# Optimization experiments

Measured on AMD Instinct MI355X. Metric: run time of the kernel, lower is better.

The kernel has to match this reference:

```python
"""One layer of a chunk-causal hybrid streaming-encoder trunk (Hymba-style parallel head groups).

Inputs:  x   (BATCH, SEQ, D_MODEL) float32 residual stream
         mem (BATCH, N_MEM, D_MODEL) float32 fixed memory tokens
         per-layer parameters stacked on a leading DEPTH axis.
Output:  (BATCH, SEQ, D_MODEL) float32.

Per layer:
  h  = RMSNorm(x)
  [fox_q|fox_k|fox_v|fox_f|hg_q|hg_f|hg_i|hg_g] = h @ W_in   (single combined input projection)
  A  = forgetting attention (FoX) over 8 heads of 64 (per-frame causal, cumulative log-forget bias)
  B  = HGRN2 gated linear recurrence, 4 heads, state 128x128, chunkwise over CHUNK frames
  x += concat(A, B) @ W_out
  x += CrossAttn(RMSNorm(x), RMSNorm(mem))       (4 heads)
  x += relu(RMSNorm(x) @ W1)^2 @ W2                (squared-ReLU MLP, d_ff = 4 D)
Final RMSNorm.
"""
import math
import jax, jax.numpy as jnp
from jax import lax
import numpy as np

D_MODEL = 1024
BATCH = 4
SEQ = 4096
DEPTH = 1

CHUNK = 64
Q_BLOCK = 128
N_MEM = 256
MIX_WIDTH = D_MODEL
FOX_WIDTH = MIX_WIDTH // 2
HGRN_WIDTH = MIX_WIDTH - FOX_WIDTH
FOX_HEAD_DIM = 64
FOX_HEADS = FOX_WIDTH // FOX_HEAD_DIM
HGRN_KEY_DIM = 128
HGRN_HEADS = HGRN_WIDTH // HGRN_KEY_DIM
HGRN_VAL_DIM = HGRN_WIDTH // HGRN_HEADS
X_HEADS = 4
X_HEAD_DIM = D_MODEL // X_HEADS
D_FF = 4 * D_MODEL
EPS = 1e-6
SPLITS = (FOX_WIDTH, FOX_WIDTH, FOX_WIDTH, FOX_HEADS, HGRN_WIDTH, HGRN_WIDTH, HGRN_WIDTH, HGRN_WIDTH)
IN_COLS = sum(SPLITS)


def rmsnorm(x, g):
    xf = x.astype(jnp.float32)
    y = xf * lax.rsqrt(jnp.mean(xf * xf, axis=-1, keepdims=True) + EPS)
    return (y * g.astype(jnp.float32)).astype(x.dtype)


def fox_attention(q, k, v, log_f):
    """q,k,v: (B,H,S,Dh); log_f: (B,H,S) float32. Per-frame causal softmax attention with
    logit[t,s] += F[t] - F[s], F = cumsum(log f). Swept in Q_BLOCK-query blocks."""
    b_, h_, s_, d_ = q.shape
    nb = s_ // Q_BLOCK
    scale = 1.0 / math.sqrt(d_)
    F = jnp.cumsum(log_f, axis=-1)
    qb = q.reshape(b_, h_, nb, Q_BLOCK, d_).transpose(2, 0, 1, 3, 4)
    Fb = F.reshape(b_, h_, nb, Q_BLOCK).transpose(2, 0, 1, 3)
    pos = jnp.arange(s_, dtype=jnp.int32).reshape(nb, Q_BLOCK)
    key_pos = jnp.arange(s_, dtype=jnp.int32)

    def block(args):
        qi, Fi, pi = args
        s = jnp.einsum('bhqd,bhkd->bhqk', qi, k).astype(jnp.float32) * scale
        s = s + Fi[..., None] - F[:, :, None, :]
        mask = pi[:, None] >= key_pos[None, :]
        s = jnp.where(mask, s, -jnp.inf)
        p = jax.nn.softmax(s, axis=-1)
        return jnp.einsum('bhqk,bhkd->bhqd', p.astype(v.dtype), v)

    out = lax.map(block, (qb, Fb, pos))
    return out.transpose(1, 2, 0, 3, 4).reshape(b_, h_, s_, d_)


def hgrn2_chunkwise(q, f_logit, i, lb):
    """q, f_logit: (B,S,H*dk); i: (B,S,H*dv); lb: (H*dk,) lower bound in (0,1).
    f = lb + (1-lb) sigmoid(f_logit); k = 1 - f; S_t = diag(f_t) S_{t-1} + k_t i_t^T; o_t = S_t^T silu(q_t).
    Returns (B,S,H,dv) float32."""
    b_, s_, _ = q.shape
    n_c = s_ // CHUNK

    def heads(t, d):
        return t.astype(jnp.float32).reshape(b_, n_c, CHUNK, HGRN_HEADS, d).transpose(1, 0, 3, 2, 4)

    lbh = lb.astype(jnp.float32).reshape(HGRN_HEADS, 1, HGRN_KEY_DIM)
    f = lbh + (1.0 - lbh) * jax.nn.sigmoid(heads(f_logit, HGRN_KEY_DIM))
    kk = 1.0 - f
    g = jnp.log(f)
    qq = jax.nn.silu(heads(q, HGRN_KEY_DIM))
    ii = heads(i, HGRN_VAL_DIM)
    causal = jnp.tril(jnp.ones((CHUNK, CHUNK), dtype=bool))

    def step(state, inp):
        qc, kc, ic, gc = inp
        bcum = jnp.cumsum(gc, axis=2)
        diff = bcum[:, :, :, None, :] - bcum[:, :, None, :, :]
        decay = jnp.exp(jnp.where(causal[:, :, None], diff, -jnp.inf))
        attn = jnp.einsum('bhtd,bhsd,bhtsd->bhts', qc, kc, decay)
        intra = jnp.einsum('bhts,bhsv->bhtv', attn, ic)
        inter = jnp.einsum('bhtd,bhdv->bhtv', qc * jnp.exp(bcum), state)
        b_last = bcum[:, :, -1]
        k_dec = kc * jnp.exp(b_last[:, :, None, :] - bcum)
        new_state = jnp.exp(b_last)[..., None] * state + jnp.einsum('bhsd,bhsv->bhdv', k_dec, ic)
        return new_state, intra + inter

    s0 = jnp.zeros((b_, HGRN_HEADS, HGRN_KEY_DIM, HGRN_VAL_DIM), jnp.float32)
    _, outs = lax.scan(step, s0, (qq, kk, ii, g))
    return outs.transpose(1, 0, 3, 2, 4).reshape(b_, s_, HGRN_HEADS, HGRN_VAL_DIM)


def memory_cross_attention(h, mem_n, w_q, w_kv, w_o):
    b_, s_, _ = h.shape
    m_ = mem_n.shape[1]
    q = (h @ w_q).reshape(b_, s_, X_HEADS, X_HEAD_DIM)
    kv = mem_n @ w_kv
    k, v = jnp.split(kv, 2, axis=-1)
    k = k.reshape(b_, m_, X_HEADS, X_HEAD_DIM)
    v = v.reshape(b_, m_, X_HEADS, X_HEAD_DIM)
    s = jnp.einsum('bshd,bmhd->bhsm', q, k).astype(jnp.float32) / math.sqrt(X_HEAD_DIM)
    p = jax.nn.softmax(s, axis=-1)
    o = jnp.einsum('bhsm,bmhd->bshd', p.astype(v.dtype), v).reshape(b_, s_, D_MODEL)
    return o @ w_o


def setup_inputs(seed: int = 0) -> dict:
    key = jax.random.key(seed)
    ks = jax.random.split(key, 20)
    nrm = lambda k, shape, s: jax.random.normal(k, shape, jnp.float32) * s
    gain = lambda k, shape: 1.0 + 0.02 * jax.random.normal(k, shape, jnp.float32)
    return {
        "x": nrm(ks[0], (BATCH, SEQ, D_MODEL), 1.0),
        "mem": nrm(ks[1], (BATCH, N_MEM, D_MODEL), 1.0),
        "norm_mix_g": gain(ks[2], (DEPTH, D_MODEL)),
        "w_in": nrm(ks[3], (DEPTH, D_MODEL, IN_COLS), D_MODEL ** -0.5),
        "fox_f_bias": 1.0 + 0.1 * jax.random.normal(ks[4], (DEPTH, FOX_HEADS), jnp.float32),
        "hgrn_lb_logits": nrm(ks[5], (DEPTH + 1, HGRN_WIDTH), 0.1),
        "hgrn_norm_g": gain(ks[6], (DEPTH, HGRN_VAL_DIM)),
        "w_out": nrm(ks[7], (DEPTH, MIX_WIDTH, D_MODEL), MIX_WIDTH ** -0.5),
        "norm_x_g": gain(ks[8], (DEPTH, D_MODEL)),
        "norm_mem_g": gain(ks[9], (DEPTH, D_MODEL)),
        "w_xq": nrm(ks[10], (DEPTH, D_MODEL, D_MODEL), D_MODEL ** -0.5),
        "w_xkv": nrm(ks[11], (DEPTH, D_MODEL, 2 * D_MODEL), D_MODEL ** -0.5),
        "w_xo": nrm(ks[12], (DEPTH, D_MODEL, D_MODEL), D_MODEL ** -0.5),
        "norm_ff_g": gain(ks[13], (DEPTH, D_MODEL)),
        "w1": nrm(ks[14], (DEPTH, D_MODEL, D_FF), D_MODEL ** -0.5),
        "w2": nrm(ks[15], (DEPTH, D_FF, D_MODEL), D_FF ** -0.5),
        "final_norm_g": gain(ks[16], (D_MODEL,)),
    }


def reference(x, mem, norm_mix_g, w_in, fox_f_bias, hgrn_lb_logits, hgrn_norm_g, w_out,
              norm_x_g, norm_mem_g, w_xq, w_xkv, w_xo, norm_ff_g, w1, w2, final_norm_g):
    b_, s_, _ = x.shape
    lbs = jnp.cumsum(jax.nn.softmax(hgrn_lb_logits.astype(jnp.float32), axis=0), axis=0)
    split_idx = list(np.cumsum(SPLITS)[:-1])
    h = x
    for l in range(DEPTH):
        hn = rmsnorm(h, norm_mix_g[l])
        proj = hn @ w_in[l]
        fq, fk, fv, ff, gq, gf, gi, gg = jnp.split(proj, split_idx, axis=-1)
        to_heads = lambda t: t.reshape(b_, s_, FOX_HEADS, FOX_HEAD_DIM).transpose(0, 2, 1, 3)
        log_f = jax.nn.log_sigmoid((ff + fox_f_bias[l]).astype(jnp.float32)).transpose(0, 2, 1)
        fox_out = fox_attention(to_heads(fq), to_heads(fk), to_heads(fv), log_f)
        fox_out = fox_out.transpose(0, 2, 1, 3).reshape(b_, s_, FOX_WIDTH)
        rec = hgrn2_chunkwise(gq, gf, gi, lbs[l])
        rec = rmsnorm(rec, hgrn_norm_g[l]) * jax.nn.silu(
            gg.astype(jnp.float32).reshape(b_, s_, HGRN_HEADS, HGRN_VAL_DIM))
        rec = rec.reshape(b_, s_, HGRN_WIDTH).astype(h.dtype)
        h = h + jnp.concatenate([fox_out, rec], axis=-1) @ w_out[l]
        mem_n = rmsnorm(mem, norm_mem_g[l])
        h = h + memory_cross_attention(rmsnorm(h, norm_x_g[l]), mem_n, w_xq[l], w_xkv[l], w_xo[l])
        u = rmsnorm(h, norm_ff_g[l]) @ w1[l]
        h = h + jnp.square(jax.nn.relu(u)) @ w2[l]
    return rmsnorm(h, final_norm_g)
```

## Files before the change

kernel.hip:

```cpp
#include <hip/hip_runtime.h>
#include <hip/hip_bf16.h>
#include <cstdio>
#include <cstdint>
#include <cmath>
namespace pg8 {
#define PG8_LAS __attribute__((address_space(3)))
typedef unsigned short bf16_t;
typedef short bf16x8 __attribute__((ext_vector_type(8)));
typedef float f32x4 __attribute__((ext_vector_type(4)));
typedef unsigned u32x4 __attribute__((ext_vector_type(4)));
constexpr int BM = 256, BK = 64, HALF = 128, HTB = HALF * BK * 2  , STAGE_BYTES = 8 * HTB, NXCD = 8, WGM = 8;

__host__ __device__ __forceinline__ int lds_byte(int r, int c) { const int st = (r >> 4) * 2 + (c >> 5), rr = r & 15, cc = c & 31, ob = rr * 64 + cc * 2; return st * 1024 + (ob ^ (((ob >> 9) & 1) << 5)); }
__host__ __device__ __forceinline__ void stage_rc(int b, int& R, int& C) { const int st = b / 1024, sb = b % 1024, swz = sb ^ (((sb >> 9) & 1) << 5); R = (st >> 1) * 16 + swz / 64; C = (st & 1) * 32 + (swz % 64) / 2; }
__host__ __device__ __forceinline__ int perm32(int rho) { const int n = rho >> 4, i = rho & 15; return 8 * (i >> 2) + 4 * n + (i & 3); }

struct Unit { int pm, pn; };
struct Gemm { const bf16_t* A; const bf16_t* Bt; int K; int ld; };

struct StaticOrder {
    int nM, nN, nwg, G, c, pmb; size_t bstride;
    __host__ __device__ void init(int M, int N, int G_, int c_, int pmb_ = 0, size_t bstride_ = 0) { nM = M / BM; nN = N / BM; nwg = nM * nN; G = G_; c = c_; pmb = pmb_; bstride = bstride_; }
    __host__ __device__ bool next(int i, Unit& u) const {
        if (c < 0) return false;
        const long L = (long)i * G + c; if (L >= nwg) return false;
        int wgid = (int)L; { const int q = nwg / NXCD, r = nwg % NXCD, xcd = wgid % NXCD, off = wgid / NXCD; wgid = (xcd < r ? xcd * (q + 1) : r * (q + 1) + (xcd - r) * q) + off; }
        const int nig = WGM * nN, gid = wgid / nig, fm = gid * WGM, gsz = (nM - fm) < WGM ? (nM - fm) : WGM;
        u.pm = fm + ((wgid % nig) % gsz); u.pn = (wgid % nig) / gsz; return true;
    }
    __device__ __forceinline__ size_t a_off(const Unit& u, size_t tstep) const { return (size_t)u.pm * tstep; }
    __device__ __forceinline__ size_t b_off(const Unit& u, size_t tstep) const { return (size_t)u.pn * tstep + (pmb ? (size_t)(u.pm / pmb) * bstride : (size_t)0); }
    __device__ __forceinline__ void a_ready(const Unit&) const {}
    __device__ __forceinline__ void done(const Unit&) const {}
};
struct SmallOrder {
    int mode, L;
    __device__ __forceinline__ bool next(int i, Unit& u) const { if (i != 0 || L < 0 || L >= 64) return false; u.pm = L >> 2; u.pn = L & 3; return true; }
    __device__ __forceinline__ size_t a_off(const Unit& u, size_t tstep) const { return mode == 0 ? (size_t)(u.pm >> 2) * tstep + (size_t)(u.pm & 3) * 512 : (size_t)(u.pm & 3) * tstep + (size_t)u.pn * 512; }
    __device__ __forceinline__ size_t b_off(const Unit& u, size_t tstep) const { return mode == 0 ? (size_t)u.pn * tstep + (size_t)(u.pm & 3) * 512 : (size_t)(u.pm >> 2) * tstep + (size_t)u.pn * 512; }
    __device__ __forceinline__ void a_ready(const Unit&) const {}
    __device__ __forceinline__ void done(const Unit&) const {}
};

__device__ __forceinline__ unsigned cvt_pk_bf16(float lo, float hi) { unsigned r; asm volatile("v_cvt_pk_bf16_f32 %0, %1, %2" : "=v"(r) : "v"(lo), "v"(hi)); return r; }
__device__ __forceinline__ u32x4 pack8(const f32x4 v0, const f32x4 v1) { u32x4 w; w.x = cvt_pk_bf16(v0[0], v0[1]); w.y = cvt_pk_bf16(v0[2], v0[3]); w.z = cvt_pk_bf16(v1[0], v1[1]); w.w = cvt_pk_bf16(v1[2], v1[3]); return w; }
__device__ __forceinline__ float silu_f(float x) { return x * __builtin_amdgcn_rcpf(1.0f + __expf(-x)); }
__device__ __forceinline__ float row_rstd(const float* ss, int row) {
    const f32x4* p = (const f32x4*)(ss + (size_t)row * 16); const f32x4 a = p[0], b = p[1], c = p[2], d = p[3];
    const float s = ((a[0] + a[1]) + (a[2] + a[3])) + ((b[0] + b[1]) + (b[2] + b[3])) + ((c[0] + c[1]) + (c[2] + c[3])) + ((d[0] + d[1]) + (d[2] + d[3]));
    return 1.0f / sqrtf(s * (1.0f / 1024.0f) + 1e-6f);
}

struct EpiBf16 {
    static constexpr bool PERM = true, AFTER_DRAIN = false;
    bf16_t* O; int ldc; int split_cols; size_t split_stride; float scale;
    __device__ __forceinline__ void operator()(const f32x4 (&acc)[2][2][4][2], const Unit& u, int wr, int wc, int fr, int fq) const {
        const int row0 = u.pm * BM + wr * 64 + fr; int colt = u.pn * BM; bf16_t* base = O;
        if (split_cols) { const int t = colt / split_cols; base += (size_t)t * split_stride; colt -= t * split_cols; }
        const int col0 = colt + wc * 32 + 8 * fq;
#pragma unroll
        for (int ai = 0; ai < 2; ++ai)
#pragma unroll
            for (int m = 0; m < 4; ++m) { bf16_t* rowp = base + (size_t)(row0 + ai * HALF + m * 16) * ldc + col0;
#pragma unroll
                for (int bj = 0; bj < 2; ++bj) *(u32x4*)(rowp + bj * HALF) = pack8(acc[ai][bj][m][0] * scale, acc[ai][bj][m][1] * scale); }
    }
};

struct EpiIn {
    static constexpr bool PERM = true, AFTER_DRAIN = false;
    bf16_t* Ob; size_t ostride; float* G; const float* lbl; float qscale;
    __device__ __forceinline__ void operator()(const f32x4 (&acc)[2][2][4][2], const Unit& u, int wr, int wc, int fr, int fq) const {
        const int grp = u.pn >> 1, row0 = u.pm * BM + wr * 64 + fr, col0 = (u.pn & 1) * BM + wc * 32 + 8 * fq;
        if (grp == 4) {
            float lb[2][8];
#pragma unroll
            for (int bj = 0; bj < 2; ++bj)
#pragma unroll
                for (int e = 0; e < 8; ++e) { const int c = col0 + bj * HALF + e; lb[bj][e] = 1.0f / (1.0f + expf(lbl[512 + c] - lbl[c])); }
#pragma unroll
            for (int ai = 0; ai < 2; ++ai)
#pragma unroll
                for (int m = 0; m < 4; ++m) { float* rowp = G + (size_t)(row0 + ai * HALF + m * 16) * 512 + col0;
#pragma unroll
                    for (int bj = 0; bj < 2; ++bj) { f32x4 o[2];
#pragma unroll
                        for (int n = 0; n < 2; ++n)
#pragma unroll
                            for (int e = 0; e < 4; ++e) { const float x = acc[ai][bj][m][n][e], sg = 1.0f / (1.0f + expf(-x)), l = lb[bj][n * 4 + e]; o[n][e] = logf(l + (1.0f - l) * sg); }
                        *(f32x4*)(rowp + bj * HALF) = o[0]; *(f32x4*)(rowp + bj * HALF + 4) = o[1]; } }
            return;
        }
        bf16_t* base = Ob + (size_t)(grp < 4 ? grp : grp - 1) * ostride; const bool act = (grp == 3 || grp == 6); const float sc = (grp == 0) ? qscale : 1.0f;
#pragma unroll
        for (int ai = 0; ai < 2; ++ai)
#pragma unroll
            for (int m = 0; m < 4; ++m) { bf16_t* rowp = base + (size_t)(row0 + ai * HALF + m * 16) * 512 + col0;
#pragma unroll
                for (int bj = 0; bj < 2; ++bj) { f32x4 v0 = acc[ai][bj][m][0], v1 = acc[ai][bj][m][1];
                    if (act) {
#pragma unroll
                        for (int e = 0; e < 4; ++e) { v0[e] = silu_f(v0[e]); v1[e] = silu_f(v1[e]); } }
                    *(u32x4*)(rowp + bj * HALF) = pack8(v0 * sc, v1 * sc); } }
    }
};

struct EpiRes {
    static constexpr bool PERM = true, AFTER_DRAIN = false;
    const float* base; float* out; bf16_t* xb; float* ss;
    __device__ __forceinline__ void operator()(const f32x4 (&acc)[2][2][4][2], const Unit& u, int wr, int wc, int fr, int fq) const {
        const int row0 = u.pm * BM + wr * 64 + fr, col0 = u.pn * BM + wc * 32 + 8 * fq;
#pragma unroll
        for (int ai = 0; ai < 2; ++ai)
#pragma unroll
            for (int m = 0; m < 4; ++m) { const int row = row0 + ai * HALF + m * 16; const size_t off = (size_t)row * 1024 + col0; float q = 0.f;
#pragma unroll
                for (int bj = 0; bj < 2; ++bj) { const f32x4 b0 = *(const f32x4*)(base + off + bj * HALF), b1 = *(const f32x4*)(base + off + bj * HALF + 4);
                    const f32x4 v0 = acc[ai][bj][m][0] + b0, v1 = acc[ai][bj][m][1] + b1;
                    *(f32x4*)(out + off + bj * HALF) = v0; *(f32x4*)(out + off + bj * HALF + 4) = v1;
                    if (xb) *(u32x4*)(xb + off + bj * HALF) = pack8(v0, v1);
                    q += ((v0[0] * v0[0] + v0[1] * v0[1]) + (v0[2] * v0[2] + v0[3] * v0[3])) + ((v1[0] * v1[0] + v1[1] * v1[1]) + (v1[2] * v1[2] + v1[3] * v1[3])); }
                q += __shfl_xor(q, 16); q += __shfl_xor(q, 32);
                if (fq == 0) ss[(size_t)row * 16 + u.pn * 4 + wc] = q; }
    }
};

struct EpiRelu2 {
    static constexpr bool PERM = true, AFTER_DRAIN = false;
    bf16_t* O; const float* ss;
    __device__ __forceinline__ void operator()(const f32x4 (&acc)[2][2][4][2], const Unit& u, int wr, int wc, int fr, int fq) const {
        const int row0 = u.pm * BM + wr * 64 + fr, col0 = u.pn * BM + wc * 32 + 8 * fq;
#pragma unroll
        for (int ai = 0; ai < 2; ++ai)
#pragma unroll
            for (int m = 0; m < 4; ++m) { const int row = row0 + ai * HALF + m * 16; const float rs = row_rstd(ss, row); bf16_t* rowp = O + (size_t)row * 4096 + col0;
#pragma unroll
                for (int bj = 0; bj < 2; ++bj) { f32x4 v0 = acc[ai][bj][m][0] * rs, v1 = acc[ai][bj][m][1] * rs;
#pragma unroll
                    for (int e = 0; e < 4; ++e) { const float a = fmaxf(v0[e], 0.f), b = fmaxf(v1[e], 0.f); v0[e] = a * a; v1[e] = b * b; }
                    *(u32x4*)(rowp + bj * HALF) = pack8(v0, v1); } }
    }
};

struct EpiSoftmax {
    static constexpr bool PERM = true, AFTER_DRAIN = true;
    bf16_t* O; const float* ss;
    __device__ __forceinline__ void fused(f32x4 (&acc)[2][2][4][2], const Unit& u, int wr, int wc, int fr, int fq, PG8_LAS unsigned char* lds, int wid, int lane) const {
        typedef float f32x2v __attribute__((ext_vector_type(2)));
        PG8_LAS f32x2v* P = (PG8_LAS f32x2v*)lds;
        const int row0 = u.pm * BM + wr * 64 + fr, col0 = u.pn * BM + wc * 32 + 8 * fq;
        float mw[2][4];
#pragma unroll
        for (int ai = 0; ai < 2; ++ai)
#pragma unroll
            for (int m = 0; m < 4; ++m) { const float rs = row_rstd(ss, row0 + ai * HALF + m * 16); float mx = -INFINITY;
#pragma unroll
                for (int bj = 0; bj < 2; ++bj)
#pragma unroll
                    for (int n = 0; n < 2; ++n) { acc[ai][bj][m][n] = acc[ai][bj][m][n] * rs; const f32x4 x = acc[ai][bj][m][n]; mx = fmaxf(mx, fmaxf(fmaxf(x[0], x[1]), fmaxf(x[2], x[3]))); }
                mx = fmaxf(mx, __shfl_xor(mx, 16)); mx = fmaxf(mx, __shfl_xor(mx, 32)); float s = 0.f;
#pragma unroll
                for (int bj = 0; bj < 2; ++bj)
#pragma unroll
                    for (int n = 0; n < 2; ++n) { f32x4 x = acc[ai][bj][m][n];
#pragma unroll
                        for (int e = 0; e < 4; ++e) { x[e] = __builtin_amdgcn_exp2f(x[e] - mx); s += x[e]; }
                        acc[ai][bj][m][n] = x; }
                s += __shfl_xor(s, 16); s += __shfl_xor(s, 32);
                mw[ai][m] = mx;
                if (fq == 0) P[(ai * HALF + wr * 64 + m * 16 + fr) * 4 + wc] = (f32x2v){mx, s}; }
        asm volatile("s_waitcnt lgkmcnt(0)" ::: "memory"); __builtin_amdgcn_s_barrier(); asm volatile("" ::: "memory");
#pragma unroll
        for (int ai = 0; ai < 2; ++ai)
#pragma unroll
            for (int m = 0; m < 4; ++m) { const int r = ai * HALF + wr * 64 + m * 16 + fr;
                const f32x2v a = P[r * 4 + 0], b = P[r * 4 + 1], c = P[r * 4 + 2], d = P[r * 4 + 3];
                const float M = fmaxf(fmaxf(a.x, b.x), fmaxf(c.x, d.x));
                const float tot = (a.y * __builtin_amdgcn_exp2f(a.x - M) + b.y * __builtin_amdgcn_exp2f(b.x - M)) + (c.y * __builtin_amdgcn_exp2f(c.x - M) + d.y * __builtin_amdgcn_exp2f(d.x - M));
                const float f = __builtin_amdgcn_exp2f(mw[ai][m] - M) / tot;
                bf16_t* rowp = O + (size_t)(row0 + ai * HALF + m * 16) * 1024 + col0;
#pragma unroll
                for (int bj = 0; bj < 2; ++bj) *(u32x4*)(rowp + bj * HALF) = pack8(acc[ai][bj][m][0] * f, acc[ai][bj][m][1] * f); }
        asm volatile("s_waitcnt lgkmcnt(0)" ::: "memory"); __builtin_amdgcn_s_barrier(); asm volatile("" ::: "memory");
    }
};

template <class Epi, class Sched, bool ALIGN_EPI = false, bool SP2 = false>
__device__ __forceinline__ void gemm_phase(PG8_LAS unsigned char* lds, const Gemm g, const Sched& S, const Epi& E) {
    const int tid = threadIdx.x, wid = __builtin_amdgcn_readfirstlane(tid >> 6), lane = tid & 63, wr = wid >> 2, wc = wid & 3, fr = lane & 15, fq = lane >> 4;
    const int K = g.K, nt = K / BK, LD = g.ld;
    unsigned voffA[2], voffB[2];
#pragma unroll
    for (int i = 0; i < 2; ++i) { int R, C; stage_rc(tid * 16 + i * 8192, R, C); const int Rb = Epi::PERM ? ((R & ~31) + perm32(R & 31)) : R;
        voffA[i] = (unsigned)(R * LD + C) * 2u; voffB[i] = (unsigned)(Rb * LD + C) * 2u; }
    const size_t kstep = (size_t)(BK * 2);
    const size_t hstep = (size_t)HALF * LD * 2;
    const size_t tstep = 2 * hstep;
    const unsigned ldsw = (unsigned)wid * 1024u;
    const int aoff = lds_byte(wr * 64 + fr, fq * 8), boff = lds_byte(wc * 32 + fr, fq * 8);
#define PG8_SA(b, h) (((b) * 2 + (h)) * HTB)
#define PG8_SB(b, h) ((4 + (b) * 2 + (h)) * HTB)
#define PG8_STAGE(bufoff, gbase, voff) do { _Pragma("unroll") for (int _i = 0; _i < 2; ++_i) \
        __builtin_amdgcn_global_load_lds((const unsigned*)((const char*)(gbase) + (voff)[_i]), (PG8_LAS unsigned*)(lds + (bufoff) + ldsw + _i * 8192), 16, 0, 0); } while (0)
#define PG8_LDA(dst, b, h) do { _Pragma("unroll") for (int m = 0; m < 4; ++m) _Pragma("unroll") for (int k = 0; k < 2; ++k) dst[m][k] = *(const PG8_LAS bf16x8*)(lds + PG8_SA(b, h) + aoff + m * 2048 + k * 1024); } while (0)
#define PG8_LDB(dst, b, h) do { _Pragma("unroll") for (int n = 0; n < 2; ++n) _Pragma("unroll") for (int k = 0; k < 2; ++k) dst[n][k] = *(const PG8_LAS bf16x8*)(lds + PG8_SB(b, h) + boff + n * 2048 + k * 1024); } while (0)
#define PG8_MMA(ai, bj, At, Bt) do { __builtin_amdgcn_s_setprio(1); _Pragma("unroll") for (int m = 0; m < 4; ++m) _Pragma("unroll") for (int n = 0; n < 2; ++n) _Pragma("unroll") for (int k = 0; k < 2; ++k) \
        acc[ai][bj][m][n] = __builtin_amdgcn_mfma_f32_16x16x32_bf16(Bt[n][k], At[m][k], acc[ai][bj][m][n], 0, 0, 0); __builtin_amdgcn_s_setprio(0); } while (0)
#define PG8_WAIT_V(n) asm volatile("s_waitcnt vmcnt(" #n ")" ::: "memory")
#define PG8_WAIT_L(n) asm volatile("s_waitcnt lgkmcnt(" #n ")" ::: "memory")
#define PG8_BAR __builtin_amdgcn_s_barrier()
#define PG8_SCHED __builtin_amdgcn_sched_barrier(0)
    Unit cur, nxt; int ui = 0;
    if (!S.next(0, cur)) return;
    f32x4 acc[2][2][4][2];
#pragma unroll
    for (int a = 0; a < 2; ++a)
#pragma unroll
        for (int b = 0; b < 2; ++b)
#pragma unroll
            for (int m = 0; m < 4; ++m)
#pragma unroll
                for (int n = 0; n < 2; ++n) acc[a][b][m][n] = (f32x4){0.f, 0.f, 0.f, 0.f};
    bf16x8 At[4][2], B0[2][2], B1[2][2];
    const char* cA = (const char*)g.A + S.a_off(cur, tstep); const char* cB = (const char*)g.Bt + S.b_off(cur, tstep);
    S.a_ready(cur);
    if constexpr (SP2) {
        PG8_STAGE(PG8_SB(0, 0), cB, voffB); PG8_STAGE(PG8_SB(0, 1), cB + hstep, voffB); PG8_STAGE(PG8_SA(0, 0), cA, voffA); PG8_STAGE(PG8_SA(0, 1), cA + hstep, voffA);
        if (wr == 1) PG8_BAR;
        PG8_WAIT_V(2); PG8_BAR;
        PG8_STAGE(PG8_SB(1, 0), cB + kstep, voffB); PG8_STAGE(PG8_SA(1, 0), cA + kstep, voffA); PG8_STAGE(PG8_SB(1, 1), cB + hstep + kstep, voffB);
        PG8_WAIT_V(6); PG8_BAR;
    } else {
        PG8_STAGE(PG8_SB(0, 0), cB, voffB); PG8_STAGE(PG8_SA(0, 0), cA, voffA); PG8_STAGE(PG8_SB(0, 1), cB + hstep, voffB); PG8_STAGE(PG8_SA(0, 1), cA + hstep, voffA);
        if (wr == 1) PG8_BAR;
        PG8_WAIT_V(4); PG8_BAR;
        PG8_STAGE(PG8_SB(1, 0), cB + kstep, voffB); PG8_STAGE(PG8_SA(1, 0), cA + kstep, voffA); PG8_STAGE(PG8_SB(1, 1), cB + hstep + kstep, voffB);
        PG8_WAIT_V(6); PG8_BAR;
    }
    for (;;) {
        const bool has_next = S.next(ui + 1, nxt);
        const char* nA = has_next ? (const char*)g.A + S.a_off(nxt, tstep) : cA; const char* nB = has_next ? (const char*)g.Bt + S.b_off(nxt, tstep) : cB;
        for (int t = 0; t < nt; t += 2) {
            const bool last = (t == nt - 2);
            const char* a1 = cA + (size_t)(t + 1) * kstep;
            const char* a2 = last ? nA : cA + (size_t)(t + 2) * kstep; const char* b2 = last ? nB : cB + (size_t)(t + 2) * kstep;
            const char* a3 = a2 + kstep; const char* b3 = b2 + kstep;
            if (last && has_next) S.a_ready(nxt);
            if constexpr (SP2) {
            PG8_LDB(B0, 0, 0); PG8_LDB(B1, 0, 1); PG8_SCHED; PG8_LDA(At, 0, 0); PG8_STAGE(PG8_SA(1, 1), a1 + hstep, voffA);
            PG8_WAIT_V(8); PG8_WAIT_L(0); PG8_BAR; PG8_MMA(0, 0, At, B0); PG8_MMA(0, 1, At, B1); PG8_BAR; PG8_SCHED;
            PG8_LDA(At, 0, 1); PG8_STAGE(PG8_SB(0, 0), b2, voffB); PG8_STAGE(PG8_SB(0, 1), b2 + hstep, voffB); PG8_STAGE(PG8_SA(0, 0), a2, voffA);
            PG8_WAIT_V(8); PG8_WAIT_L(0); PG8_BAR; PG8_MMA(1, 0, At, B0); PG8_MMA(1, 1, At, B1); PG8_BAR; PG8_SCHED;
            PG8_LDB(B0, 1, 0); PG8_LDB(B1, 1, 1); PG8_SCHED; PG8_LDA(At, 1, 0); PG8_STAGE(PG8_SA(0, 1), a2 + hstep, voffA);
            PG8_WAIT_V(8); PG8_WAIT_L(0); PG8_BAR; PG8_MMA(0, 0, At, B0); PG8_MMA(0, 1, At, B1); PG8_BAR; PG8_SCHED;
            PG8_LDA(At, 1, 1); PG8_STAGE(PG8_SB(1, 0), b3, voffB); PG8_STAGE(PG8_SB(1, 1), b3 + hstep, voffB); PG8_STAGE(PG8_SA(1, 0), a3, voffA);
            PG8_WAIT_V(8); PG8_WAIT_L(0); PG8_BAR; PG8_MMA(1, 0, At, B0); PG8_MMA(1, 1, At, B1); PG8_BAR; PG8_SCHED;
            } else {
            PG8_LDB(B0, 0, 0); PG8_SCHED; PG8_LDA(At, 0, 0); PG8_STAGE(PG8_SA(1, 1), a1 + hstep, voffA);
            PG8_WAIT_L(8); PG8_BAR; PG8_WAIT_L(0); PG8_MMA(0, 0, At, B0); PG8_BAR; PG8_SCHED;
            PG8_LDB(B1, 0, 1); PG8_STAGE(PG8_SB(0, 0), b2, voffB);
            PG8_BAR; PG8_WAIT_L(0); PG8_MMA(0, 1, At, B1); PG8_BAR;
            PG8_LDA(At, 0, 1); PG8_STAGE(PG8_SA(0, 0), a2, voffA);
            PG8_BAR; PG8_WAIT_L(0); PG8_MMA(1, 0, At, B0); PG8_BAR; PG8_SCHED;
            PG8_STAGE(PG8_SB(0, 1), b2 + hstep, voffB);
            PG8_WAIT_V(6); PG8_BAR; PG8_MMA(1, 1, At, B1); PG8_BAR;
            PG8_LDB(B0, 1, 0); PG8_SCHED; PG8_LDA(At, 1, 0); PG8_STAGE(PG8_SA(0, 1), a2 + hstep, voffA);
            PG8_WAIT_L(8); PG8_BAR; PG8_WAIT_L(0); PG8_MMA(0, 0, At, B0); PG8_BAR; PG8_SCHED;
            PG8_LDB(B1, 1, 1); PG8_STAGE(PG8_SB(1, 0), b3, voffB);
            PG8_BAR; PG8_WAIT_L(0); PG8_MMA(0, 1, At, B1); PG8_BAR;
            PG8_LDA(At, 1, 1); PG8_STAGE(PG8_SA(1, 0), a3, voffA);
            PG8_BAR; PG8_WAIT_L(0); PG8_MMA(1, 0, At, B0); PG8_BAR; PG8_SCHED;
            PG8_STAGE(PG8_SB(1, 1), b3 + hstep, voffB);
            PG8_WAIT_V(6); PG8_BAR; PG8_MMA(1, 1, At, B1); PG8_BAR;
            }
        }
        if constexpr (ALIGN_EPI) { if (wr == 0) PG8_BAR; }
        if constexpr (!Epi::AFTER_DRAIN) { E(acc, cur, wr, wc, fr, fq); S.done(cur); }
        if (!has_next) break;
#pragma unroll
        for (int a = 0; a < 2; ++a)
#pragma unroll
            for (int b = 0; b < 2; ++b)
#pragma unroll
                for (int m = 0; m < 4; ++m)
#pragma unroll
                    for (int n = 0; n < 2; ++n) acc[a][b][m][n] = (f32x4){0.f, 0.f, 0.f, 0.f};
        cur = nxt; cA = nA; cB = nB; ++ui;
        if constexpr (ALIGN_EPI) { if (wr == 1) PG8_BAR; }
    }
    PG8_WAIT_V(0);
    if constexpr (!ALIGN_EPI) { if (wr == 0) PG8_BAR; }
    PG8_BAR;
    if constexpr (Epi::AFTER_DRAIN) { E.fused(acc, cur, wr, wc, fr, fq, lds, wid, lane); S.done(cur); }
#undef PG8_SA
#undef PG8_SB
#undef PG8_STAGE
#undef PG8_LDA
#undef PG8_LDB
#undef PG8_MMA
#undef PG8_WAIT_V
#undef PG8_WAIT_L
#undef PG8_BAR
#undef PG8_SCHED
}
}

#ifndef PG8_SP2
#define PG8_SP2 true
#endif
#ifndef PG8_ALIGN
#define PG8_ALIGN true
#endif
namespace attn_body {
using bf16=__hip_bfloat16;
using bf16x8=__attribute__((ext_vector_type(8)))short;
using s16x4=__attribute__((ext_vector_type(4)))short;
using f32x16=__attribute__((ext_vector_type(16)))float;
using u32x4=__attribute__((ext_vector_type(4)))unsigned;
using f32x4v=__attribute__((ext_vector_type(4)))float;
constexpr int BATCH=4,NHEAD=8,SEQ=4096,D=64,DM=NHEAD*D,DMO=1024;
constexpr int NW=8,QBLK=32,QB=QBLK*NW,KVBLK=64,NQB=SEQ/QB;
constexpr int ATTN_PITCH=DM, ATTN_UNIT_ROWS=QB;
__device__ __forceinline__ int crow(int r,int hi){return (r&3)+8*(r>>2)+4*hi;}
#define SBAR() __builtin_amdgcn_sched_barrier(0)
__device__ __forceinline__ void cmask(f32x16&p0,f32x16&p1,int jb,int qrel,int hi){
  const float NEG=-INFINITY; int kb=64*jb+4*hi;
  #pragma unroll
  for(int r=0;r<16;++r){int kv=kb+(r&3)+8*(r>>2); if(kv>qrel)p0[r]=NEG; if(kv+32>qrel)p1[r]=NEG;}
}

constexpr int NSLOT=3, SLOTB=8192;
constexpr int LDS_K=0, LDS_V=NSLOT*SLOTB, LDS_WS=2*NSLOT*SLOTB, LDS_OST=LDS_WS+NW*64*4, LDS_F=LDS_OST+NW*4096, LDS_BYTES=LDS_F+SEQ*4;
constexpr float C2=0.125f*1.4426950408889634f;
__device__ __forceinline__ void glds16(const void*gsrc,unsigned lds_dst){unsigned keep;
  asm volatile("s_mov_b32 %0, m0\n\ts_mov_b32 m0, %2\n\ts_nop 0\n\tglobal_load_lds_dwordx4 %1, off\n\ts_mov_b32 m0, %0":"=&s"(keep):"v"(gsrc),"s"(lds_dst):"memory");}
__device__ __forceinline__ float max3f(float a,float b,float c){float r;asm("v_max3_f32 %0, %1, %2, %3":"=v"(r):"v"(a),"v"(b),"v"(c));return r;}
__device__ __forceinline__ float max2f(float a,float b){float r;asm("v_max_f32_e32 %0, %1, %2":"=v"(r):"v"(a),"v"(b));return r;}
__device__ __forceinline__ float fadd_s(float a,float b){float r;asm("v_add_f32_e32 %0, %1, %2":"=v"(r):"v"(a),"v"(b));return r;}
__device__ __forceinline__ float fsub_s(float a,float b){float r;asm("v_sub_f32_e32 %0, %1, %2":"=v"(r):"v"(a),"v"(b));return r;}
typedef float f32x2_t __attribute__((ext_vector_type(2))); typedef __bf16 bf16x2_t __attribute__((ext_vector_type(2)));
__device__ __forceinline__ unsigned cvtpk_s(float lo,float hi){f32x2_t v={lo,hi};bf16x2_t b=__builtin_convertvector(v,bf16x2_t);return __builtin_bit_cast(unsigned,b);}
#define WAIT_BAR(N) asm volatile("s_waitcnt vmcnt(" #N ") lgkmcnt(0)\n\ts_barrier":::"memory")

__device__ __forceinline__ void qkt(f32x16&p0,f32x16&p1,const char*Kslot,const bf16x8*qr,int r32,int hi){
  const char*kb=Kslot+hi*1024+r32*16;
  #pragma unroll
  for(int d0=0;d0<4;++d0){
    const bf16x8 b0=*reinterpret_cast<const bf16x8*>(kb+d0*2048);
    const bf16x8 b1=*reinterpret_cast<const bf16x8*>(kb+d0*2048+512);
    {p0=__builtin_amdgcn_mfma_f32_32x32x16_bf16(b0,qr[d0],p0,0,0,0);p1=__builtin_amdgcn_mfma_f32_32x32x16_bf16(b1,qr[d0],p1,0,0,0);}}
}
typedef __attribute__((address_space(3))) const char* lds_cptr;
typedef short v4i16_t __attribute__((ext_vector_type(4)));
__device__ __forceinline__ void kload8(bf16x8*kf,lds_cptr kp){
  kf[0]=*(const __attribute__((address_space(3))) bf16x8*)(kp);      kf[1]=*(const __attribute__((address_space(3))) bf16x8*)(kp+512);
  kf[2]=*(const __attribute__((address_space(3))) bf16x8*)(kp+2048); kf[3]=*(const __attribute__((address_space(3))) bf16x8*)(kp+2560);
  kf[4]=*(const __attribute__((address_space(3))) bf16x8*)(kp+4096); kf[5]=*(const __attribute__((address_space(3))) bf16x8*)(kp+4608);
  kf[6]=*(const __attribute__((address_space(3))) bf16x8*)(kp+6144); kf[7]=*(const __attribute__((address_space(3))) bf16x8*)(kp+6656);
}
__device__ __forceinline__ void kload2(bf16x8*kf,lds_cptr kp,int j){ kf[2*j]=*(const __attribute__((address_space(3))) bf16x8*)(kp+j*2048); kf[2*j+1]=*(const __attribute__((address_space(3))) bf16x8*)(kp+j*2048+512); }
__device__ __forceinline__ s16x4 vtr(lds_cptr p){ return __builtin_bit_cast(s16x4,__builtin_amdgcn_ds_read_tr16_b64_v4i16((__attribute__((address_space(3))) v4i16_t*)p)); }
__device__ __forceinline__ float rowmax(const f32x16&p0,const f32x16&p1){
  float a=max3f(p0[0],p0[1],p1[0]),b=max3f(p0[2],p0[3],p1[1]);a=max3f(a,p1[2],p1[3]);
  #pragma unroll
  for(int r=4;r<16;r+=4){a=max3f(a,p0[r],p0[r+1]);b=max3f(b,p0[r+2],p0[r+3]);a=max3f(a,p1[r],p1[r+1]);b=max3f(b,p1[r+2],p1[r+3]);}
  const float m=max2f(a,b);
  auto rr=__builtin_amdgcn_permlane32_swap(__float_as_uint(m),__float_as_uint(m),false,false);
  return max2f(__uint_as_float(rr[0]),__uint_as_float(rr[1]));
}
__device__ __forceinline__ void pv(f32x16*o,int vb,bf16x8 pa0,bf16x8 pa1,bf16x8 pa2,bf16x8 pa3){
  #pragma unroll
  for(int d0=0;d0<2;++d0){s16x4 lo[4],hi[4];
    #pragma unroll
    for(int ks=0;ks<4;++ks){
      asm volatile("ds_read_b64_tr_b16 %0,%1 offset:%c2":"=&v"(lo[ks]):"v"(vb),"i"(d0*4096+ks*1024):"memory");
      asm volatile("ds_read_b64_tr_b16 %0,%1 offset:%c2":"=&v"(hi[ks]):"v"(vb),"i"(d0*4096+ks*1024+512):"memory");}
    asm volatile("s_waitcnt lgkmcnt(0)":::"memory");SBAR();
    #define PK(k) (bf16x8){lo[k][0],lo[k][1],lo[k][2],lo[k][3],hi[k][0],hi[k][1],hi[k][2],hi[k][3]}
    o[d0]=__builtin_amdgcn_mfma_f32_32x32x16_bf16(pa0,PK(0),o[d0],0,0,0);
    o[d0]=__builtin_amdgcn_mfma_f32_32x32x16_bf16(pa1,PK(1),o[d0],0,0,0);
    o[d0]=__builtin_amdgcn_mfma_f32_32x32x16_bf16(pa2,PK(2),o[d0],0,0,0);
    o[d0]=__builtin_amdgcn_mfma_f32_32x32x16_bf16(pa3,PK(3),o[d0],0,0,0);
    #undef PK
  }
}

#ifndef ATTN_STORE16
#define ATTN_STORE16(p,v) (*(u32x4*)(p)=(v))
#endif
template<int THRL> __device__ __forceinline__ void attn_unit(int b,int h,int qb,const bf16*Q,const bf16*__restrict__ K,const bf16*__restrict__ V,bf16*O,const float*__restrict__ Fp,char*shm){
  const int tid=threadIdx.x,lane=tid&63,r32=lane&31,hi=lane>>5; const int wid=__builtin_amdgcn_readfirstlane(tid>>6);
  const long rowbase=(long)b*SEQ; const int q0=qb*QB;
  const bf16*Qw=Q+(rowbase+q0+wid*QBLK)*DM+h*D;
  const bf16*Kh=K+rowbase*DM+h*D,*Vh=V+rowbase*DM+h*D;
  const unsigned lds0=(unsigned)(uintptr_t)shm;
  float*wsf=(float*)(shm+LDS_WS)+wid*64;
  const bf16*ksrc=Kh+(long)lane*DM+wid*8;
  const bf16*vsrc=Vh+(long)(16*(wid&3)+(lane>>2))*DM+(wid>>2)*32+(lane&3)*8;
  const unsigned kdst=lds0+LDS_K+wid*1024, vdst=lds0+LDS_V+wid*1024;
  #define DMA_K(t,slot) glds16(ksrc+(long)(t)*KVBLK*DM,(unsigned)__builtin_amdgcn_readfirstlane(kdst+(slot)))
  #define DMA_V(t,slot) glds16(vsrc+(long)(t)*KVBLK*DM,(unsigned)__builtin_amdgcn_readfirstlane(vdst+(slot)))
  const int vb0=(int)(lds0+LDS_V)+((lane>>4)&1)*32+(lane&3)*8+(4*hi+((lane&15)>>2))*64;
  const char*Kbase=shm+LDS_K; bf16x8 kf[8];
  const lds_cptr shm3=(lds_cptr)shm; const lds_cptr kp0=shm3+LDS_K+hi*1024+r32*16; const lds_cptr vp0=shm3+LDS_V+((lane>>4)&1)*32+(lane&3)*8+(4*hi+((lane&15)>>2))*64;
  const int NT=(q0+QB)/KVBLK;
  { const float*Fg=Fp+((long)b*NHEAD+h)*SEQ; float*Fl=(float*)(shm+LDS_F);
    for(int i=tid*4;i<q0+QB;i+=NW*64*4)*(f32x4v*)(Fl+i)=*(const f32x4v*)(Fg+i); }
  const lds_cptr fl3=shm3+LDS_F+hi*16;
  DMA_K(0,0);DMA_V(0,0);DMA_K(1,SLOTB);
  bf16x8 qr[4];
  #pragma unroll
  for(int d0=0;d0<4;++d0)qr[d0]=*reinterpret_cast<const bf16x8*>(&Qw[(long)r32*DM+d0*16+hi*8]);
  float mhat=0.f,l_reg=0.f,aq=0.f,fqv=0.f;f32x16 o[2];o[0]=f32x16{};o[1]=f32x16{};
  const int qrel=wid*QBLK+r32;
  #define CMASK(P0,P1,t) do{int jb_=(t)-(NT-4); if(jb_>=0)cmask(P0,P1,jb_,qrel,hi);}while(0)
  bool resc=false;
  #define START(P0,P1) do{ const float rm=rowmax(P0,P1); resc=false; \
    { const float dl=rm; mhat=fadd_s(mhat,dl); \
      _Pragma("unroll") for(int r=0;r<16;++r){P0[r]=fsub_s(P0[r],dl);P1[r]=fsub_s(P1[r],dl);} \
      aq=fqv-mhat; } \
    _Pragma("unroll") for(int r=0;r<16;++r)P0[r]=__builtin_amdgcn_exp2f(P0[r]); }while(0)
  #define RESC() do{ if(resc){ asm volatile("s_waitcnt lgkmcnt(0)":::"memory"); \
      _Pragma("unroll") for(int d_=0;d_<2;++d_) _Pragma("unroll") for(int r=0;r<16;++r)o[d_][r]*=wsf[crow(r,hi)]; } }while(0)
  f32x16 pA0,pA1,pB0,pB1;
  #define BLD(X0,X1,tt) do{ const lds_cptr fp_=fl3+(tt)*256; _Pragma("unroll") for(int j_=0;j_<4;++j_){ const f32x4v a_=*(const __attribute__((address_space(3))) f32x4v*)(fp_+j_*32); const f32x4v b_=*(const __attribute__((address_space(3))) f32x4v*)(fp_+j_*32+128); \
      X0[4*j_]=a_[0];X0[4*j_+1]=a_[1];X0[4*j_+2]=a_[2];X0[4*j_+3]=a_[3]; X1[4*j_]=b_[0];X1[4*j_+1]=b_[1];X1[4*j_+2]=b_[2];X1[4*j_+3]=b_[3]; } }while(0)
  #define BSUB(X0,X1) do{ _Pragma("unroll") for(int r_=0;r_<16;++r_){X0[r_]=aq-X0[r_];X1[r_]=aq-X1[r_];} }while(0)
  int sl_prev=0,sl_cur=0,sl_next=SLOTB;
  #define ROT() do{sl_prev=sl_cur;sl_cur=sl_next;sl_next=(sl_next==(NSLOT-1)*SLOTB)?0:sl_next+SLOTB;}while(0)
  DMA_K(2,2*SLOTB);
  WAIT_BAR(3);
  fqv=*(const __attribute__((address_space(3))) float*)(shm3+LDS_F+(q0+wid*QBLK+r32)*4); aq=fqv;
  BLD(pA0,pA1,0); BSUB(pA0,pA1);
  qkt(pA0,pA1,Kbase,qr,r32,hi);asm volatile("s_nop 15\n\ts_nop 7":"+v"(pA0),"+v"(pA1));CMASK(pA0,pA1,0);
  START(pA0,pA1);
  _Pragma("unroll") for(int r=0;r<16;++r)pA1[r]=__builtin_amdgcn_exp2f(pA1[r]);
  BLD(pB0,pB1,1); BSUB(pB0,pB1);
  WAIT_BAR(0);
  DMA_K(3,0);DMA_V(1,SLOTB);
  ROT();
  kload8(kf,kp0+sl_cur);
  WAIT_BAR(2);
  s16x4 vlo[8],vhi[8]; u32x4 pw0,pw1,pw2,pw3;
  #define PKW(P,B) cvtpk_s(P[B],P[B+1])
  #define PAF(k) __builtin_bit_cast(bf16x8,pw##k)
  #define VFR(i) (bf16x8){vlo[i][0],vlo[i][1],vlo[i][2],vlo[i][3],vhi[i][0],vhi[i][1],vhi[i][2],vhi[i][3]}
  #define PIN(x) asm volatile("":"+v"(x))
  #define MX3(a,b,c) __builtin_fmaxf(__builtin_fmaxf((a),(b)),(c))
  #define GAPA(MF,A0,A1,A2,A3,W0,W1,PW) do{ MF; sacc+=A0; sacc+=A1; sacc+=A2; sacc+=A3; PIN(sacc); W0; W1; PIN(PW); SBAR(); }while(0)
  #define EX(v) __builtin_amdgcn_exp2f(v)
  #define GAPB(MF,X,B) do{ MF; X[B]=EX(X[B]); X[B+1]=EX(X[B+1]); X[B+2]=EX(X[B+2]); X[B+3]=EX(X[B+3]); PIN(X); SBAR(); }while(0)
  #define VRD(i) do{ vlo[i]=vtr(vp_+(((i)>>2)*4096+((i)&3)*1024)); vhi[i]=vtr(vp_+(((i)>>2)*4096+((i)&3)*1024+512)); }while(0)
  #define KRD(G,j) do{ if(G){ kload2(kf,kp0+sl_next,j); SBAR(); } }while(0)
  #define STEP(C0,C1,P0,P1,t,GK,GV,GL) do{ SBAR(); \
    const lds_cptr vp_=vp0+sl_prev; \
    VRD(0); SBAR(); float sacc=(P0[0]+P0[1]); \
    GAPA(C0=__builtin_amdgcn_mfma_f32_32x32x16_bf16(kf[0],qr[0],C0,0,0,0), P0[2],P0[3],P0[4],P0[5],     pw0[0]=PKW(P0,0), pw0[1]=PKW(P0,2), pw0); \
    VRD(4); SBAR(); GAPA(C1=__builtin_amdgcn_mfma_f32_32x32x16_bf16(kf[1],qr[0],C1,0,0,0), P0[6],P0[7],P0[8],P0[9],     pw0[2]=PKW(P0,4), pw0[3]=PKW(P0,6), pw0); \
    VRD(1); SBAR(); GAPA(C0=__builtin_amdgcn_mfma_f32_32x32x16_bf16(kf[2],qr[1],C0,0,0,0),   P0[10],P0[11],P0[12],P0[13], pw1[0]=PKW(P0,8), pw1[1]=PKW(P0,10), pw1); \
    VRD(5); SBAR(); GAPA(C1=__builtin_amdgcn_mfma_f32_32x32x16_bf16(kf[3],qr[1],C1,0,0,0),   P0[14],P0[15],P1[0],P1[1],   pw1[2]=PKW(P0,12),pw1[3]=PKW(P0,14), pw1); \
    VRD(2); SBAR(); GAPA(C0=__builtin_amdgcn_mfma_f32_32x32x16_bf16(kf[4],qr[2],C0,0,0,0),   P1[2],P1[3],P1[4],P1[5],     pw2[0]=PKW(P1,0), pw2[1]=PKW(P1,2), pw2); \
    VRD(6); SBAR(); GAPA(C1=__builtin_amdgcn_mfma_f32_32x32x16_bf16(kf[5],qr[2],C1,0,0,0),   P1[6],P1[7],P1[8],P1[9],     pw2[2]=PKW(P1,4), pw2[3]=PKW(P1,6), pw2); \
    VRD(3); SBAR(); GAPA(C0=__builtin_amdgcn_mfma_f32_32x32x16_bf16(kf[6],qr[3],C0,0,0,0),   P1[10],P1[11],P1[12],P1[13], pw3[0]=PKW(P1,8), pw3[1]=PKW(P1,10), pw3); \
    VRD(7); SBAR(); GAPA(C1=__builtin_amdgcn_mfma_f32_32x32x16_bf16(kf[7],qr[3],C1,0,0,0),   P1[14],P1[15],0.f,0.f,       pw3[2]=PKW(P1,12),pw3[3]=PKW(P1,14), pw3); \
    l_reg+=sacc; \
    if(GK){DMA_K((t)+3,sl_cur);} if(GV){DMA_V((t)+1,sl_next);} \
    CMASK(C0,C1,t); \
    { float a=MX3(C0[0],C0[1],C1[0]),b=MX3(C0[2],C0[3],C1[1]); a=MX3(a,C1[2],C1[3]); \
      _Pragma("unroll") for(int r=4;r<16;r+=4){a=MX3(a,C0[r],C0[r+1]);b=MX3(b,C0[r+2],C0[r+3]);a=MX3(a,C1[r],C1[r+1]);b=MX3(b,C1[r+2],C1[r+3]);} \
      float rm=__builtin_fmaxf(a,b); { auto rr=__builtin_amdgcn_permlane32_swap(__float_as_uint(rm),__float_as_uint(rm),false,false); rm=__builtin_fmaxf(__uint_as_float(rr[0]),__uint_as_float(rr[1])); } \
      resc=false; \
      if(__builtin_expect(__any(rm>(float)THRL),0)){ const float dl=__builtin_fmaxf(rm,0.f); mhat+=dl; \
        _Pragma("unroll") for(int r=0;r<16;++r){C0[r]-=dl;C1[r]-=dl;} \
        aq=fqv-mhat; \
        const float f=__builtin_amdgcn_exp2f(-dl); l_reg*=f; if(hi==0)wsf[r32]=f; resc=true; } } \
    SBAR(); \
    if(GL){ BLD(P0,P1,(t)+1); SBAR(); } \
    GAPB(o[0]=__builtin_amdgcn_mfma_f32_32x32x16_bf16(PAF(0),VFR(0),o[0],0,0,0), C0,0); \
    GAPB(o[1]=__builtin_amdgcn_mfma_f32_32x32x16_bf16(PAF(0),VFR(4),o[1],0,0,0), C0,4); \
    KRD(GL,0); GAPB(o[0]=__builtin_amdgcn_mfma_f32_32x32x16_bf16(PAF(1),VFR(1),o[0],0,0,0), C0,8); \
    KRD(GL,1); GAPB(o[1]=__builtin_amdgcn_mfma_f32_32x32x16_bf16(PAF(1),VFR(5),o[1],0,0,0), C0,12); \
    KRD(GL,2); GAPB(o[0]=__builtin_amdgcn_mfma_f32_32x32x16_bf16(PAF(2),VFR(2),o[0],0,0,0), C1,0); \
    KRD(GL,3); GAPB(o[1]=__builtin_amdgcn_mfma_f32_32x32x16_bf16(PAF(2),VFR(6),o[1],0,0,0), C1,4); \
    GAPB(o[0]=__builtin_amdgcn_mfma_f32_32x32x16_bf16(PAF(3),VFR(3),o[0],0,0,0), C1,8); \
    GAPB(o[1]=__builtin_amdgcn_mfma_f32_32x32x16_bf16(PAF(3),VFR(7),o[1],0,0,0), C1,12); \
    if(GL){ BSUB(P0,P1); SBAR(); } \
    }while(0)
  int t=1;
  #undef CMASK
  #define CMASK(P0,P1,t) do{}while(0)
  for(;t+5<NT;t+=2){
    STEP(pB0,pB1,pA0,pA1,t,true,true,true);     WAIT_BAR(2); RESC(); ROT();
    STEP(pA0,pA1,pB0,pB1,t+1,true,true,true);   WAIT_BAR(2); RESC(); ROT();
  }
  #undef CMASK
  #define CMASK(P0,P1,t) do{int jb_=(t)-(NT-4); if(jb_>=0)cmask(P0,P1,jb_,qrel,hi);}while(0)
  #define ENDW(tt) do{ if((tt)+3<NT){WAIT_BAR(2);} else if((tt)+2<NT){WAIT_BAR(1);} else {WAIT_BAR(0);} }while(0)
  for(;t+1<NT;t+=2){
    STEP(pB0,pB1,pA0,pA1,t,(t+3<NT),(t+1<NT),(t+1<NT));       ENDW(t);   RESC(); ROT();
    STEP(pA0,pA1,pB0,pB1,t+1,(t+4<NT),(t+2<NT),(t+2<NT));     ENDW(t+1); RESC(); ROT();
  }
  STEP(pB0,pB1,pA0,pA1,NT-1,false,false,false); RESC();
  { float sacc=pB0[0]+pB0[1]; _Pragma("unroll") for(int r=2;r<16;++r)sacc+=pB0[r]; _Pragma("unroll") for(int r=0;r<16;++r)sacc+=pB1[r]; l_reg+=sacc;
    pw0=(u32x4){PKW(pB0,0),PKW(pB0,2),PKW(pB0,4),PKW(pB0,6)};pw1=(u32x4){PKW(pB0,8),PKW(pB0,10),PKW(pB0,12),PKW(pB0,14)};pw2=(u32x4){PKW(pB1,0),PKW(pB1,2),PKW(pB1,4),PKW(pB1,6)};pw3=(u32x4){PKW(pB1,8),PKW(pB1,10),PKW(pB1,12),PKW(pB1,14)};
    SBAR(); pv(o,vb0+sl_cur,PAF(0),PAF(1),PAF(2),PAF(3)); }
  #undef PKW
  #undef PAF
  #undef VFR
  #undef PIN
  #undef MX3
  #undef GAPA
  #undef GAPB
  #undef EX
  #undef VRD
  #undef KRD
  #undef STEP
  #undef ENDW
  {auto rr=__builtin_amdgcn_permlane32_swap(__float_as_uint(l_reg),__float_as_uint(l_reg),false,false);l_reg=__uint_as_float(rr[0])+__uint_as_float(rr[1]);}
  if(hi==0)wsf[32+r32]=l_reg;asm volatile("s_waitcnt lgkmcnt(0)":::"memory");
  float rli[16];
  #pragma unroll
  for(int r=0;r<16;++r)rli[r]=__builtin_amdgcn_rcpf(wsf[32+crow(r,hi)]);
  bf16*Ow=O+(rowbase+q0+wid*QBLK)*DMO+h*D;
  { bf16*stg=(bf16*)(shm+LDS_OST)+wid*2048;
    #pragma unroll
    for(int r=0;r<16;++r){const int orow=crow(r,hi);
      #pragma unroll
      for(int d0=0;d0<2;++d0)stg[orow*64+d0*32+r32]=__float2bfloat16(o[d0][r]*rli[r]);}
    asm volatile("s_waitcnt lgkmcnt(0)":::"memory");
    #pragma unroll
    for(int i=0;i<4;++i){const int row=i*8+(lane>>3),ch=lane&7; const u32x4 v=*(const u32x4*)(stg+row*64+ch*8); ATTN_STORE16(Ow+(long)row*DMO+ch*8,v);} }
  asm volatile("s_waitcnt lgkmcnt(0)\n\ts_barrier":::"memory");
  #undef BLD
  #undef BSUB
  #undef DMA_K
  #undef DMA_V
  #undef CMASK
  #undef START
  #undef RESC
  #undef ROT
}
constexpr int ATTN_LDS_BYTES=LDS_BYTES;
struct AttnTensors { const bf16* Q; const bf16* K; const bf16* V; bf16* O; const float* F; };
struct AttnUnit { int bh; int qb; };
struct StaticOrder {
  int vcu;
  __device__ __forceinline__ explicit StaticOrder(int grid,int block):vcu((block%8)*(grid/8)+block/8){}
  __device__ __forceinline__ bool next(int i,AttnUnit&u)const{ if(i>=2||vcu>=256)return false; const int s=vcu&7; u.bh=vcu>>3; u.qb=(i==0)?15-s:s; return true; }
  __device__ __forceinline__ void a_ready(const AttnUnit&)const{}
  __device__ __forceinline__ void done(const AttnUnit&)const{}
};
template<class Sched,int THRL=8> __device__ __forceinline__ void attn_phase(char*lds,const AttnTensors&T,const Sched&S){
  AttnUnit u;
  for(int i=0;S.next(i,u);++i){ S.a_ready(u); attn_unit<THRL>(u.bh/NHEAD,u.bh%NHEAD,u.qb,T.Q,T.K,T.V,T.O,T.F,lds); S.done(u); }
}
#undef SBAR
#undef WAIT_BAR
}
constexpr int NWAVES = 8;
#ifndef MK_N_LAUNCHES
#define MK_N_LAUNCHES 1
#endif
constexpr int N_PHASES = 11;
constexpr int N_LAUNCHES = MK_N_LAUNCHES;
static_assert(N_LAUNCHES == 1 || N_LAUNCHES == N_PHASES, "MK_N_LAUNCHES is 1 or 11");

constexpr int BATCH = 4, SEQ = 4096, D = 1024, M = BATCH * SEQ, NMEM = 256, MMEM = BATCH * NMEM, FF = 4096;
constexpr int INC = 3592, NIN = 3584;
constexpr int FOXH = 8, HGH = 4, CH = 64, NCH = SEQ / CH, NUNIT = BATCH * HGH * NCH;
constexpr float EPS = 1e-6f;
constexpr float LOG2E = 1.4426950408889634f;

constexpr size_t MiB = 1u << 20;
constexpr size_t WS_CTL = 0, CTL_ZERO_BYTES = 64 * 1024;
constexpr size_t WS_LOGF = 1 * MiB;
constexpr size_t WS_FCUM = WS_LOGF + MiB / 2;
constexpr size_t WS_DEC = 2 * MiB;
constexpr size_t WS_SS = 2 * MiB + MiB / 2;
constexpr size_t WS_MEMN = 4 * MiB, WS_KMEM = 6 * MiB, WS_VMEM = 8 * MiB, WS_WKT = 10 * MiB, WS_VWT = 18 * MiB;
constexpr size_t WS_WIN = 26 * MiB, WS_WXKV = 33 * MiB, WS_WOUT = 37 * MiB, WS_WQ = 39 * MiB, WS_WXO = 41 * MiB, WS_W1 = 43 * MiB, WS_W2 = 51 * MiB;
constexpr size_t WS_XN = 60 * MiB;
constexpr size_t WS_AO = 92 * MiB;
constexpr size_t WS_Q = 124 * MiB, WS_K = 140 * MiB, WS_V = 156 * MiB, WS_GQ = 172 * MiB, WS_GI = 188 * MiB, WS_GG = 204 * MiB, WS_G = 220 * MiB;
constexpr size_t WS_H = 124 * MiB;
constexpr size_t WS_END = 252 * MiB;

constexpr int CW_BAR = 4096;
constexpr int RING_OFF = 0, RING_BYTES = 131072;
constexpr int LDSCTL_OFF = RING_BYTES, MISC_OFF = LDSCTL_OFF + 320;
constexpr int LDS_BYTES = 147456;
static_assert(MISC_OFF + 128 <= LDS_BYTES, "LDS map");

#define GAS __attribute__((address_space(1)))
#define LAS __attribute__((address_space(3)))
typedef unsigned short bf16;
typedef unsigned v4u __attribute__((ext_vector_type(4)));
typedef unsigned v2u __attribute__((ext_vector_type(2)));
typedef float f32x4 __attribute__((ext_vector_type(4)));
typedef float f32x2 __attribute__((ext_vector_type(2)));
typedef short bf16x8 __attribute__((ext_vector_type(8)));
typedef GAS unsigned gu32;
#define RLX_AGENT __ATOMIC_RELAXED, __HIP_MEMORY_SCOPE_AGENT
#define LDS_WAIT() asm volatile("s_waitcnt lgkmcnt(0)" ::: "memory")
#define VM_WAIT() asm volatile("s_waitcnt vmcnt(0)" ::: "memory")
__device__ __forceinline__ unsigned f2bf(float f) { unsigned u = __builtin_bit_cast(unsigned, f); return (u + 0x7fffu + ((u >> 16) & 1u)) >> 16; }
__device__ __forceinline__ unsigned pk2(float lo, float hi) { return f2bf(lo) | (f2bf(hi) << 16); }
__device__ __forceinline__ float bf2f(unsigned short b) { return __builtin_bit_cast(float, (unsigned)b << 16); }
#define XB_TMO      128
#define XB_XCNT(j)  (256  + 64 * (j))
#define XB_XSUB(j)  (1280 + 64 * (j))
#define XB_XGEN(j)  (2304 + 64 * (j))
#define XB_TOP      3328
#define XB_TOPGEN   3392
#define XCD_BAR_WORDS 3456
#define XB_SPIN_CAP (1u << 18)

__device__ __forceinline__ unsigned xb_ld(unsigned* p)              { return __hip_atomic_load(p, __ATOMIC_RELAXED, __HIP_MEMORY_SCOPE_AGENT); }
__device__ __forceinline__ unsigned xb_add(unsigned* p, unsigned v) { return __hip_atomic_fetch_add(p, v, __ATOMIC_RELAXED, __HIP_MEMORY_SCOPE_AGENT); }
__device__ __forceinline__ unsigned xb_xcc_id() { return (unsigned)__builtin_amdgcn_s_getreg((3 << 11) | 20) & 0xFu; }
#define XB_SPIN(cond, bar) do { unsigned _sp = 0; while (cond) { __builtin_amdgcn_s_sleep(1); \
    if ((++_sp & 255u) == 0u) { if (xb_ld(&(bar)[XB_TMO])) break; if (_sp > XB_SPIN_CAP) { atomicAdd(&(bar)[XB_TMO], 1u); break; } } } } while (0)

struct XcdBarrier {
    unsigned* bar; unsigned x;
    volatile LAS unsigned* st;
};

__device__ __forceinline__ XcdBarrier xcd_barrier_post(unsigned* bar, volatile LAS unsigned* st) {
    XcdBarrier b; b.bar = bar; b.x = xb_xcc_id(); b.st = st;
    if (threadIdx.x == 0) (void)xb_add(&bar[XB_XCNT(b.x)], 1u);
    return b;
}
__device__ __forceinline__ void xcd_barrier_complete(unsigned* bar, unsigned x, unsigned& nloc, unsigned& nx) {
    const unsigned G = gridDim.x * gridDim.y * gridDim.z;
    unsigned sum, cnt, mine, sp = 0u;
    for (;;) {
        sum = 0u; cnt = 0u; mine = 0u;
#pragma unroll
        for (unsigned j = 0; j < 16; ++j) { const unsigned c = xb_ld(&bar[XB_XCNT(j)]); sum += c; cnt += (c > 0u) ? 1u : 0u; mine = (j == x) ? c : mine; }
        if (sum == G) break;
        __builtin_amdgcn_s_sleep(1);
        if ((++sp & 255u) == 0u) { if (xb_ld(&bar[XB_TMO])) break; if (sp > XB_SPIN_CAP) { atomicAdd(&bar[XB_TMO], 1u); break; } }
    }
    nloc = mine > 0u ? mine : 1u; nx = cnt > 0u ? cnt : 1u;
}

__device__ __forceinline__ void xcd_barrier(const XcdBarrier& b) {
    asm volatile("s_waitcnt vmcnt(0)" ::: "memory");
    __syncthreads();
    if (threadIdx.x == 0) {
        unsigned* bar = b.bar;
        __builtin_amdgcn_s_waitcnt(0);
        unsigned nloc = b.st[0], nx = b.st[1];
        if (nloc == 0u) { xcd_barrier_complete(bar, b.x, nloc, nx); b.st[0] = nloc; b.st[1] = nx; }
        const unsigned old = xb_add(&bar[XB_XSUB(b.x)], 1u);
        const unsigned gen = old / nloc;
        if (old + 1u == (gen + 1u) * nloc) {
            __builtin_amdgcn_fence(__ATOMIC_RELEASE, "agent");
            asm volatile("s_waitcnt vmcnt(0)" ::: "memory");
            const unsigned og = xb_add(&bar[XB_TOP], 1u);
            const unsigned tg = og / nx;
            if (og + 1u == (tg + 1u) * nx) xb_add(&bar[XB_TOPGEN], 1u);
            else XB_SPIN(xb_ld(&bar[XB_TOPGEN]) == tg, bar);
            __builtin_amdgcn_fence(__ATOMIC_ACQUIRE, "agent");
            xb_add(&bar[XB_XGEN(b.x)], 1u);
            asm volatile("s_waitcnt vmcnt(0)" ::: "memory");
        } else {
            XB_SPIN(xb_ld(&bar[XB_XGEN(b.x)]) == gen, bar);
            __builtin_amdgcn_fence(__ATOMIC_ACQUIRE, "agent");
            asm volatile("s_waitcnt vmcnt(0)" ::: "memory");
        }
    }
    __syncthreads();
}
struct Frame {
    LAS unsigned char* lds;
    volatile LAS unsigned* MISC;
    gu32* ctl;
    int tid, lane, wave;
    int vcu, G;
    const float* in[17]; float* out; unsigned char* ws;
};
__device__ __forceinline__ float wave_sum(float v) {
#pragma unroll
    for (int o = 1; o < 64; o <<= 1) v += __shfl_xor(v, o);
    return v;
}
__device__ __forceinline__ void p0_transpose_item(const float* W, int ldw, int src_off, int ncols, int K, bf16* WT, int row_off, const float* gk, LAS float* scr, int item, int lane) {
    const int nblk = ncols / 32, kb = item / nblk, nb = item % nblk, k0 = 64 * kb, n0 = 32 * nb;
#pragma unroll 8
    for (int i = 0; i < 32; ++i) { const int kk = 2 * i + (lane >> 5); float w = W[(size_t)(k0 + kk) * ldw + src_off + n0 + (lane & 31)]; if (gk) w *= gk[k0 + kk]; scr[kk * 33 + (lane & 31)] = w; }
    LDS_WAIT(); asm volatile("" ::: "memory");
    const int c = lane & 7;
#pragma unroll
    for (int j = 0; j < 4; ++j) { const int n = (lane >> 3) + 8 * j; const LAS float* s = scr + (8 * c) * 33 + n;
        v4u o; o.x = pk2(s[0 * 33], s[1 * 33]); o.y = pk2(s[2 * 33], s[3 * 33]); o.z = pk2(s[4 * 33], s[5 * 33]); o.w = pk2(s[6 * 33], s[7 * 33]);
        *(GAS v4u*)(WT + (size_t)(row_off + n0 + n) * K + k0 + 8 * c) = o; }
    LDS_WAIT(); asm volatile("" ::: "memory");
}
__device__ __forceinline__ void p0_prologue(Frame& F) {
    constexpr int SCR_STRIDE = 8704;
    LAS float* scr = (LAS float*)(F.lds + RING_OFF + F.wave * SCR_STRIDE);
    LAS float* Wf = (LAS float*)(F.lds + RING_OFF + 8 * SCR_STRIDE);
    const float* x = F.in[0]; const float* mem = F.in[1]; const float* gmix = F.in[2]; const float* w_in = F.in[3]; const float* fbias = F.in[4];
    bf16* XN = (bf16*)(F.ws + WS_XN); bf16* MEMN = (bf16*)(F.ws + WS_MEMN); float* LOGF = (float*)(F.ws + WS_LOGF);
    for (int k = F.tid; k < 1024; k += NWAVES * 64) { const f32x4* p = (const f32x4*)(w_in + (size_t)k * INC + 1536); const int sl = ((k & 3) * 4 + (k >> 8)) * 64 + ((k >> 2) & 63); *(LAS f32x4*)(Wf + sl * 8) = p[0]; *(LAS f32x4*)(Wf + sl * 8 + 4) = p[1]; }
    __syncthreads();
    const int gw = F.vcu * NWAVES + F.wave, NGW = F.G * NWAVES;
    for (int m = gw; m < M; m += NGW) {
        const GAS f32x4* xr = (const GAS f32x4*)(x + (size_t)m * D) + F.lane; const GAS f32x4* gr = (const GAS f32x4*)gmix + F.lane;
        f32x4 v[4]; float s = 0.f;
#pragma unroll
        for (int j = 0; j < 4; ++j) { v[j] = xr[64 * j]; s += (v[j].x * v[j].x + v[j].y * v[j].y) + (v[j].z * v[j].z + v[j].w * v[j].w); }
        const float rstd = 1.0f / sqrtf(wave_sum(s) * (1.f / D) + EPS);
        float ff[8];
#pragma unroll
        for (int h = 0; h < 8; ++h) ff[h] = 0.f;
        GAS v2u* o8 = (GAS v2u*)(XN + (size_t)m * D) + F.lane;
#pragma unroll
        for (int j = 0; j < 4; ++j) { const f32x4 g = gr[64 * j]; const f32x4 hn = v[j] * rstd * g;
            v2u w; w.x = pk2(hn.x, hn.y); w.y = pk2(hn.z, hn.w); o8[64 * j] = w;
#pragma unroll
            for (int e = 0; e < 4; ++e) { const LAS float* wf = Wf + ((e * 4 + j) * 64 + F.lane) * 8; const f32x4 w0 = *(const LAS f32x4*)wf, w1 = *(const LAS f32x4*)(wf + 4);
                ff[0] += hn[e] * w0[0]; ff[1] += hn[e] * w0[1]; ff[2] += hn[e] * w0[2]; ff[3] += hn[e] * w0[3]; ff[4] += hn[e] * w1[0]; ff[5] += hn[e] * w1[1]; ff[6] += hn[e] * w1[2]; ff[7] += hn[e] * w1[3]; } }
        float mine = 0.f;
#pragma unroll
        for (int h = 0; h < 8; ++h) { const float t = wave_sum(ff[h]); if (F.lane == h) mine = t; }
        if (F.lane < 8) { const float z = mine + fbias[F.lane]; LOGF[(size_t)m * 8 + F.lane] = fminf(z, 0.f) - log1pf(expf(-fabsf(z))); }
    }
    for (int m = gw; m < MMEM; m += NGW) {
        const GAS f32x4* xr = (const GAS f32x4*)(mem + (size_t)m * D) + F.lane; const GAS f32x4* gr = (const GAS f32x4*)F.in[9] + F.lane;
        f32x4 v[4]; float s = 0.f;
#pragma unroll
        for (int j = 0; j < 4; ++j) { v[j] = xr[64 * j]; s += (v[j].x * v[j].x + v[j].y * v[j].y) + (v[j].z * v[j].z + v[j].w * v[j].w); }
        const float rstd = 1.0f / sqrtf(wave_sum(s) * (1.f / D) + EPS);
        GAS v2u* o8 = (GAS v2u*)(MEMN + (size_t)m * D) + F.lane;
#pragma unroll
        for (int j = 0; j < 4; ++j) { const f32x4 hn = v[j] * rstd * gr[64 * j]; v2u w; w.x = pk2(hn.x, hn.y); w.y = pk2(hn.z, hn.w); o8[64 * j] = w; }
    }
    { const float* wq = F.in[10]; const float* gx = F.in[8]; bf16* WQ = (bf16*)(F.ws + WS_WQ);
      for (int k = gw; k < D; k += NGW) { const float g = gx[k]; const GAS f32x4* r = (const GAS f32x4*)(wq + (size_t)k * D) + F.lane; GAS v2u* o8 = (GAS v2u*)(WQ + (size_t)k * D) + F.lane;
#pragma unroll
          for (int j = 0; j < 4; ++j) { const f32x4 w = r[64 * j] * g; v2u p; p.x = pk2(w.x, w.y); p.y = pk2(w.z, w.w); o8[64 * j] = p; } } }
    constexpr int I_A = 16 * 48, I_B = 16 * 64, I_KV = 16 * 64, I_O = 16 * 32, I_XO = 16 * 32, I_1 = 16 * 128, I_2 = 64 * 32;
    constexpr int NITEMS = I_A + I_B + I_KV + I_O + I_XO + I_1 + I_2;
    for (int it = gw; it < NITEMS; it += NGW) {
        int r = it;
        if (r < I_A) { p0_transpose_item(w_in, INC, 0, 1536, D, (bf16*)(F.ws + WS_WIN), 0, nullptr, scr, r, F.lane); continue; } r -= I_A;
        if (r < I_B) { p0_transpose_item(w_in, INC, 1544, 2048, D, (bf16*)(F.ws + WS_WIN), 1536, nullptr, scr, r, F.lane); continue; } r -= I_B;
        if (r < I_KV) { p0_transpose_item(F.in[11], 2 * D, 0, 2 * D, D, (bf16*)(F.ws + WS_WXKV), 0, nullptr, scr, r, F.lane); continue; } r -= I_KV;
        if (r < I_O) { p0_transpose_item(F.in[7], D, 0, D, D, (bf16*)(F.ws + WS_WOUT), 0, nullptr, scr, r, F.lane); continue; } r -= I_O;
        if (r < I_XO) { p0_transpose_item(F.in[12], D, 0, D, D, (bf16*)(F.ws + WS_WXO), 0, nullptr, scr, r, F.lane); continue; } r -= I_XO;
        if (r < I_1) { p0_transpose_item(F.in[14], FF, 0, FF, D, (bf16*)(F.ws + WS_W1), 0, F.in[13], scr, r, F.lane); continue; } r -= I_1;
        p0_transpose_item(F.in[15], D, 0, D, FF, (bf16*)(F.ws + WS_W2), 0, nullptr, scr, r, F.lane);
    }
    __syncthreads();
}
__device__ __forceinline__ void fcumsum(Frame& F, int bh) {
    const float* LOGF = (const float*)(F.ws + WS_LOGF); float* FC = (float*)(F.ws + WS_FCUM);
    LAS double* wt = (LAS double*)(F.lds + RING_OFF);
    const int b = bh >> 3, h = bh & 7, s0 = F.tid * 8;
    double v[8]; double run = 0.0;
#pragma unroll
    for (int i = 0; i < 8; ++i) { run += (double)LOGF[((size_t)b * SEQ + s0 + i) * 8 + h]; v[i] = run; }
    double inc = run;
#pragma unroll
    for (int o = 1; o < 64; o <<= 1) { const double t = __shfl_up(inc, o); if (F.lane >= o) inc += t; }
    if (F.lane == 63) wt[F.wave] = inc;
    __syncthreads();
    double base = inc - run;
    for (int w = 0; w < F.wave; ++w) base += wt[w];
#pragma unroll
    for (int i = 0; i < 8; ++i) FC[(size_t)bh * SEQ + s0 + i] = (float)((base + v[i]) * (double)LOG2E);
    __syncthreads();
}
constexpr int P72 = 72, P136 = 136;
#define HG_FRAG(base, row, pitch, kk) (*(const LAS bf16x8*)((base) + ((row) * (pitch) + (kk)) ))
__device__ __forceinline__ void hg_it_task(const bf16* GI, int row0, int hc, LAS bf16* IT, int task) {
    const int vp = task & 63, sb = task >> 6, v = 2 * vp, s0 = 8 * sb;
    unsigned w[8];
#pragma unroll
    for (int j = 0; j < 8; ++j) w[j] = *(const GAS unsigned*)(GI + (size_t)(row0 + s0 + j) * 512 + hc + v);
    v4u lo, hi;
    lo.x = (w[0] & 0xffffu) | (w[1] << 16); lo.y = (w[2] & 0xffffu) | (w[3] << 16); lo.z = (w[4] & 0xffffu) | (w[5] << 16); lo.w = (w[6] & 0xffffu) | (w[7] << 16);
    hi.x = (w[0] >> 16) | (w[1] & 0xffff0000u); hi.y = (w[2] >> 16) | (w[3] & 0xffff0000u); hi.z = (w[4] >> 16) | (w[5] & 0xffff0000u); hi.w = (w[6] >> 16) | (w[7] & 0xffff0000u);
    *(LAS v4u*)(IT + v * P72 + s0) = lo; *(LAS v4u*)(IT + (v + 1) * P72 + s0) = hi;
}
__device__ __forceinline__ void hg_local_states(Frame& F) {
    const float* G = (const float*)(F.ws + WS_G); const bf16* GI = (const bf16*)(F.ws + WS_GI); float* LT = F.out; float* DEC = (float*)(F.ws + WS_DEC);
    LAS bf16* KD = (LAS bf16*)(F.lds + RING_OFF);
    LAS bf16* IT = KD + 128 * P72;
    const int fr = F.lane & 15, fq = F.lane >> 4;
    for (int uid = F.vcu; uid < NUNIT; uid += F.G) {
        const int b = uid >> 8, h = (uid >> 6) & 3, c = uid & 63, row0 = b * SEQ + c * CH, hc = h * 128;
        if (F.tid < 128) {
            const int d = F.tid; float r = 0.f;
            for (int sb = 7; sb >= 0; --sb) {
                float gv[8];
#pragma unroll
                for (int j = 0; j < 8; ++j) gv[j] = G[(size_t)(row0 + sb * 8 + j) * 512 + hc + d];
                float kd[8];
#pragma unroll
                for (int j = 7; j >= 0; --j) { kd[j] = (1.0f - __expf(gv[j])) * __expf(r); r += gv[j]; }
                v4u o; o.x = pk2(kd[0], kd[1]); o.y = pk2(kd[2], kd[3]); o.z = pk2(kd[4], kd[5]); o.w = pk2(kd[6], kd[7]);
                *(LAS v4u*)(KD + d * P72 + sb * 8) = o;
            }
            DEC[(size_t)uid * 128 + d] = __expf(r);
        } else {
            for (int task = F.tid - 128; task < 512; task += 384) hg_it_task(GI, row0, hc, IT, task);
        }
        __syncthreads();
        f32x4 acc[8];
#pragma unroll
        for (int n = 0; n < 8; ++n) acc[n] = (f32x4){0.f, 0.f, 0.f, 0.f};
#pragma unroll
        for (int kk = 0; kk < 2; ++kk) { const bf16x8 a = HG_FRAG(IT, 16 * F.wave + fr, P72, 32 * kk + 8 * fq);
#pragma unroll
            for (int n = 0; n < 8; ++n) { const bf16x8 bq = HG_FRAG(KD, 16 * n + fr, P72, 32 * kk + 8 * fq); acc[n] = __builtin_amdgcn_mfma_f32_16x16x32_bf16(bq, a, acc[n], 0, 0, 0); } }
        float* lt = LT + (size_t)uid * 16384 + (size_t)(16 * F.wave + fr) * 128 + 4 * fq;
#pragma unroll
        for (int n = 0; n < 8; ++n) *(GAS f32x4*)(lt + 16 * n) = acc[n];
        __syncthreads();
    }
}
__device__ __forceinline__ void hg_scan(Frame& F) {
    const float* LT = F.out; const float* DEC = (const float*)(F.ws + WS_DEC); bf16* SP = (bf16*)(F.ws + WS_XN);
    for (int idx = F.vcu * (NWAVES * 64) + F.tid; idx < 16 * 128 * 64; idx += F.G * NWAVES * 64) {
        const int bh = idx >> 13, rem = idx & 8191, v = rem >> 6, d2 = (rem & 63) * 2;
        float s0 = 0.f, s1 = 0.f;
        for (int c0 = 0; c0 < NCH; c0 += 8) {
            f32x2 l[8], dc[8];
#pragma unroll
            for (int j = 0; j < 8; ++j) { const size_t uid = (size_t)bh * 64 + c0 + j; l[j] = *(const GAS f32x2*)(LT + uid * 16384 + v * 128 + d2); dc[j] = *(const GAS f32x2*)(DEC + uid * 128 + d2); }
#pragma unroll
            for (int j = 0; j < 8; ++j) { const size_t uid = (size_t)bh * 64 + c0 + j;
                *(GAS unsigned*)(SP + uid * 16384 + v * 128 + d2) = pk2(s0, s1);
                s0 = dc[j].x * s0 + l[j].x; s1 = dc[j].y * s1 + l[j].y; }
        }
    }
}
__device__ __forceinline__ void hg_outputs(Frame& F) {
    const float* G = (const float*)(F.ws + WS_G); const bf16* GQ = (const bf16*)(F.ws + WS_GQ); const bf16* GI = (const bf16*)(F.ws + WS_GI); const bf16* GG = (const bf16*)(F.ws + WS_GG);
    const bf16* SPg = (const bf16*)(F.ws + WS_XN); bf16* AO = (bf16*)(F.ws + WS_AO); const float* gn = F.in[6];
    LAS bf16* QT = (LAS bf16*)(F.lds + RING_OFF);
    LAS bf16* KT = QT + 64 * P136;
    LAS bf16* IT = KT + 64 * P136;
    LAS bf16* SP = IT + 128 * P72;
    LAS bf16* AT = SP + 128 * P136;
    LAS float* RS = (LAS float*)(AT + 64 * P72);
    const int fr = F.lane & 15, fq = F.lane >> 4, mt = F.wave & 3, nh = F.wave >> 2;
    for (int uid = F.vcu; uid < NUNIT; uid += F.G) {
        const int b = uid >> 8, h = (uid >> 6) & 3, c = uid & 63, row0 = b * SEQ + c * CH, hc = h * 128;
        if (F.tid < 128) {
            const int d = F.tid; float bc = 0.f;
            for (int sb = 0; sb < 8; ++sb) {
                float gv[8]; unsigned short qv[8];
#pragma unroll
                for (int j = 0; j < 8; ++j) { gv[j] = G[(size_t)(row0 + sb * 8 + j) * 512 + hc + d]; qv[j] = GQ[(size_t)(row0 + sb * 8 + j) * 512 + hc + d]; }
#pragma unroll
                for (int j = 0; j < 8; ++j) { bc += gv[j]; const int s = sb * 8 + j;
                    QT[s * P136 + d] = (bf16)f2bf(bf2f(qv[j]) * __expf(bc)); KT[s * P136 + d] = (bf16)f2bf((1.0f - __expf(gv[j])) * __expf(-bc)); }
            }
        } else {
            for (int task = F.tid - 128; task < 512; task += 384) hg_it_task(GI, row0, hc, IT, task);
            for (int ch = F.tid - 128; ch < 2048; ch += 384) { const int v = ch >> 4, cc = ch & 15; *(LAS v4u*)(SP + v * P136 + cc * 8) = *(const GAS v4u*)(SPg + (size_t)uid * 16384 + v * 128 + cc * 8); }
        }
        __syncthreads();
        {
            f32x4 a2[2] = {(f32x4){0.f, 0.f, 0.f, 0.f}, (f32x4){0.f, 0.f, 0.f, 0.f}};
#pragma unroll
            for (int kk = 0; kk < 4; ++kk) { const bf16x8 a = HG_FRAG(QT, 16 * mt + fr, P136, 32 * kk + 8 * fq);
#pragma unroll
                for (int n = 0; n < 2; ++n) { const bf16x8 bq = HG_FRAG(KT, 16 * (2 * nh + n) + fr, P136, 32 * kk + 8 * fq); a2[n] = __builtin_amdgcn_mfma_f32_16x16x32_bf16(bq, a, a2[n], 0, 0, 0); } }
            const int t = 16 * mt + fr;
#pragma unroll
            for (int n = 0; n < 2; ++n) { const int s = 16 * (2 * nh + n) + 4 * fq; v2u w;
                w.x = pk2(s <= t ? a2[n][0] : 0.f, s + 1 <= t ? a2[n][1] : 0.f); w.y = pk2(s + 2 <= t ? a2[n][2] : 0.f, s + 3 <= t ? a2[n][3] : 0.f);
                *(LAS v2u*)(AT + t * P72 + s) = w; }
        }
        __syncthreads();
        f32x4 acc[4];
#pragma unroll
        for (int n = 0; n < 4; ++n) acc[n] = (f32x4){0.f, 0.f, 0.f, 0.f};
#pragma unroll
        for (int kk = 0; kk < 2; ++kk) { const bf16x8 a = HG_FRAG(AT, 16 * mt + fr, P72, 32 * kk + 8 * fq);
#pragma unroll
            for (int n = 0; n < 4; ++n) { const bf16x8 bq = HG_FRAG(IT, 16 * (4 * nh + n) + fr, P72, 32 * kk + 8 * fq); acc[n] = __builtin_amdgcn_mfma_f32_16x16x32_bf16(bq, a, acc[n], 0, 0, 0); } }
#pragma unroll
        for (int kk = 0; kk < 4; ++kk) { const bf16x8 a = HG_FRAG(QT, 16 * mt + fr, P136, 32 * kk + 8 * fq);
#pragma unroll
            for (int n = 0; n < 4; ++n) { const bf16x8 bq = HG_FRAG(SP, 16 * (4 * nh + n) + fr, P136, 32 * kk + 8 * fq); acc[n] = __builtin_amdgcn_mfma_f32_16x16x32_bf16(bq, a, acc[n], 0, 0, 0); } }
        float q = 0.f;
#pragma unroll
        for (int n = 0; n < 4; ++n) q += (acc[n][0] * acc[n][0] + acc[n][1] * acc[n][1]) + (acc[n][2] * acc[n][2] + acc[n][3] * acc[n][3]);
        q += __shfl_xor(q, 16); q += __shfl_xor(q, 32);
        const int t = 16 * mt + fr;
        if (fq == 0) RS[t * 2 + nh] = q;
        __syncthreads();
        const float rstd = 1.0f / sqrtf((RS[t * 2] + RS[t * 2 + 1]) * (1.0f / 128.0f) + EPS);
#pragma unroll
        for (int n = 0; n < 4; ++n) { const int v = 16 * (4 * nh + n) + 4 * fq; const f32x4 g4 = *(const GAS f32x4*)(gn + v);
            const v2u gg = *(const GAS v2u*)(GG + (size_t)(row0 + t) * 512 + hc + v);
            const float o0 = acc[n][0] * rstd * g4[0] * bf2f((unsigned short)(gg.x & 0xffffu)), o1 = acc[n][1] * rstd * g4[1] * bf2f((unsigned short)(gg.x >> 16));
            const float o2 = acc[n][2] * rstd * g4[2] * bf2f((unsigned short)(gg.y & 0xffffu)), o3 = acc[n][3] * rstd * g4[3] * bf2f((unsigned short)(gg.y >> 16));
            v2u w; w.x = pk2(o0, o1); w.y = pk2(o2, o3); *(GAS v2u*)(AO + (size_t)(row0 + t) * 1024 + 512 + hc + v) = w; }
        __syncthreads();
    }
}
struct Args { const float* in[17]; float* out; unsigned char* ws; int ph_lo, ph_hi, li, pad; };
__global__ void __launch_bounds__(NWAVES * 64, 2) fwd_mega(Args args) {
    extern __shared__ __attribute__((aligned(16))) unsigned char lds[];
    Frame F;
    F.lds = (LAS unsigned char*)lds;
    F.MISC = (volatile LAS unsigned*)(F.lds + MISC_OFF);
    F.tid = threadIdx.x; F.lane = F.tid & 63; F.wave = __builtin_amdgcn_readfirstlane(F.tid >> 6);
    F.G = gridDim.x; { const int bx = blockIdx.x; F.vcu = (F.G % 8 == 0) ? (bx % 8) * (F.G / 8) + bx / 8 : bx; }
    F.ws = args.ws; F.out = args.out; F.ctl = (gu32*)(args.ws + WS_CTL);
#pragma unroll
    for (int i = 0; i < 17; ++i) F.in[i] = args.in[i];
    unsigned char* ws = args.ws;
    for (int u = F.tid; u < (LDS_BYTES - LDSCTL_OFF) / 4; u += NWAVES * 64) ((LAS unsigned*)(F.lds + LDSCTL_OFF))[u] = 0u;
    __syncthreads();
    XcdBarrier bar; bar.bar = (unsigned*)(F.ctl + CW_BAR); bar.x = 0; bar.st = nullptr;
    if (N_LAUNCHES == 1) bar = xcd_barrier_post((unsigned*)(F.ctl + CW_BAR), F.MISC + 8);
#define GRID_BAR() do { if (N_LAUNCHES == 1) xcd_barrier(bar); } while (0)
    const int lo = args.ph_lo, hi = args.ph_hi;
#define IN(k) (lo <= (k) && (k) < hi)
#define BOTH(k) (IN(k) && IN((k) + 1))
    const int cb = (int)blockIdx.x;
    float* SS = (float*)(ws + WS_SS);
    bf16* XB = (bf16*)(ws + WS_XN); bf16* AO = (bf16*)(ws + WS_AO);

    if (IN(0)) { p0_prologue(F); if (BOTH(0)) GRID_BAR(); }

    if (IN(1)) {
        if (cb >= 160 && cb < 192) fcumsum(F, cb - 160);
        { pg8::Gemm g{(const pg8::bf16_t*)(ws + WS_XN), (const pg8::bf16_t*)(ws + WS_WIN), D, D}; pg8::StaticOrder S; S.init(M, NIN, F.G, cb);
          pg8::EpiIn E; E.Ob = (pg8::bf16_t*)(ws + WS_Q); E.ostride = (size_t)(WS_K - WS_Q) / 2;
          static_assert(WS_V - WS_K == WS_K - WS_Q && WS_GQ - WS_V == WS_K - WS_Q && WS_GI - WS_GQ == WS_K - WS_Q && WS_GG - WS_GI == WS_K - WS_Q, "group outputs equally spaced");
          E.G = (float*)(ws + WS_G); E.lbl = F.in[5]; E.qscale = attn_body::C2;
          pg8::gemm_phase<pg8::EpiIn, pg8::StaticOrder, PG8_ALIGN, PG8_SP2>(F.lds + RING_OFF, g, S, E); }
        { pg8::Gemm g{(const pg8::bf16_t*)(ws + WS_MEMN), (const pg8::bf16_t*)(ws + WS_WXKV), D, D}; pg8::StaticOrder S; S.init(MMEM, 2 * D, F.G, (cb >= 128 && cb < 160) ? cb - 128 : -1);
          pg8::EpiBf16 E{(pg8::bf16_t*)(ws + WS_KMEM), D, D, (size_t)(WS_VMEM - WS_KMEM) / 2, 1.0f};
          pg8::gemm_phase<pg8::EpiBf16, pg8::StaticOrder, PG8_ALIGN, PG8_SP2>(F.lds + RING_OFF, g, S, E); }
        if (BOTH(1)) GRID_BAR();
    }

    if (IN(2)) {
        { const attn_body::AttnTensors AT{(const attn_body::bf16*)(ws + WS_Q), (const attn_body::bf16*)(ws + WS_K), (const attn_body::bf16*)(ws + WS_V), (attn_body::bf16*)(ws + WS_AO), (const float*)(ws + WS_FCUM)};
          const attn_body::StaticOrder S((int)F.G, (int)blockIdx.x);
          attn_body::attn_phase<attn_body::StaticOrder>((char*)lds + RING_OFF, AT, S); }
        __syncthreads();
        hg_local_states(F);
        { const bool wk = cb < 64; pg8::Gemm g{(const pg8::bf16_t*)(ws + (wk ? WS_KMEM : WS_WXO)), (const pg8::bf16_t*)(ws + (wk ? WS_WQ : WS_VMEM)), 256, D};
          pg8::SmallOrder S{wk ? 0 : 1, cb < 128 ? (cb & 63) : -1};
          pg8::EpiBf16 E{(pg8::bf16_t*)(ws + (wk ? WS_WKT : WS_VWT)), D, 0, 0, wk ? 0.0625f * LOG2E : 1.0f};
          pg8::gemm_phase<pg8::EpiBf16, pg8::SmallOrder, PG8_ALIGN, PG8_SP2>(F.lds + RING_OFF, g, S, E); }
        if (BOTH(2)) GRID_BAR();
    }
    if (IN(3)) { hg_scan(F); if (BOTH(3)) GRID_BAR(); }
    if (IN(4)) { hg_outputs(F); if (BOTH(4)) GRID_BAR(); }
    if (IN(5)) {
        pg8::Gemm g{(const pg8::bf16_t*)AO, (const pg8::bf16_t*)(ws + WS_WOUT), D, D}; pg8::StaticOrder S; S.init(M, D, F.G, cb);
        pg8::EpiRes E{F.in[0], F.out, (pg8::bf16_t*)XB, SS};
        pg8::gemm_phase<pg8::EpiRes, pg8::StaticOrder, PG8_ALIGN, PG8_SP2>(F.lds + RING_OFF, g, S, E);
        if (BOTH(5)) GRID_BAR();
    }
    if (IN(6)) {
        pg8::Gemm g{(const pg8::bf16_t*)XB, (const pg8::bf16_t*)(ws + WS_WKT), D, D}; pg8::StaticOrder S; S.init(M, D, F.G, cb, SEQ / 256, (size_t)D * D * 2);
        pg8::EpiSoftmax E{(pg8::bf16_t*)AO, SS};
        if (F.G == 256) pg8::gemm_phase<pg8::EpiSoftmax, pg8::StaticOrder, false, PG8_SP2>(F.lds + RING_OFF, g, S, E);
        if (BOTH(6)) GRID_BAR();
    }
    if (IN(7)) {
        pg8::Gemm g{(const pg8::bf16_t*)AO, (const pg8::bf16_t*)(ws + WS_VWT), D, D}; pg8::StaticOrder S; S.init(M, D, F.G, cb, SEQ / 256, (size_t)D * D * 2);
        pg8::EpiRes E{F.out, F.out, (pg8::bf16_t*)XB, SS};
        pg8::gemm_phase<pg8::EpiRes, pg8::StaticOrder, PG8_ALIGN, PG8_SP2>(F.lds + RING_OFF, g, S, E);
        if (BOTH(7)) GRID_BAR();
    }
    if (IN(8)) {
        pg8::Gemm g{(const pg8::bf16_t*)XB, (const pg8::bf16_t*)(ws + WS_W1), D, D}; pg8::StaticOrder S; S.init(M, FF, F.G, cb);
        pg8::EpiRelu2 E{(pg8::bf16_t*)(ws + WS_H), SS};
        pg8::gemm_phase<pg8::EpiRelu2, pg8::StaticOrder, PG8_ALIGN, PG8_SP2>(F.lds + RING_OFF, g, S, E);
        if (BOTH(8)) GRID_BAR();
    }
    if (IN(9)) {
        pg8::Gemm g{(const pg8::bf16_t*)(ws + WS_H), (const pg8::bf16_t*)(ws + WS_W2), FF, FF}; pg8::StaticOrder S; S.init(M, D, F.G, cb);
        pg8::EpiRes E{F.out, F.out, nullptr, SS};
        pg8::gemm_phase<pg8::EpiRes, pg8::StaticOrder, PG8_ALIGN, PG8_SP2>(F.lds + RING_OFF, g, S, E);
        if (BOTH(9)) GRID_BAR();
    }
    if (IN(10)) {
        const int gw = F.vcu * NWAVES + F.wave, NGW = F.G * NWAVES; const GAS f32x4* gr = (const GAS f32x4*)F.in[16] + F.lane;
        for (int m = gw; m < M; m += NGW) {
            GAS f32x4* xr = (GAS f32x4*)(F.out + (size_t)m * D) + F.lane; f32x4 v[4]; float s = 0.f;
#pragma unroll
            for (int j = 0; j < 4; ++j) { v[j] = xr[64 * j]; s += (v[j].x * v[j].x + v[j].y * v[j].y) + (v[j].z * v[j].z + v[j].w * v[j].w); }
            const float rstd = 1.0f / sqrtf(wave_sum(s) * (1.f / D) + EPS);
#pragma unroll
            for (int j = 0; j < 4; ++j) xr[64 * j] = v[j] * rstd * gr[64 * j];
        }
    }
#undef IN
#undef BOTH
}

extern "C" void kernel_launch(void* const* d_in, const int* in_sizes, int n_in, void* d_out, int out_size, void* d_ws, size_t ws_size, hipStream_t stream) {
    static int grid = 0;
    if (grid == 0) {
        if (n_in != 17 || in_sizes[0] != M * D || out_size != M * D || ws_size < WS_END) { fprintf(stderr, "kernel_launch: unexpected problem (n_in %d, in0 %d, out %d, ws %zu); nothing launched\n", n_in, n_in > 0 ? in_sizes[0] : -1, out_size, ws_size); grid = -1; return; }
        int dev = 0, cus = 0, per_cu = 0;
        if (hipGetDevice(&dev) != hipSuccess || hipDeviceGetAttribute(&cus, hipDeviceAttributeMultiprocessorCount, dev) != hipSuccess) { fprintf(stderr, "kernel_launch: device query failed\n"); grid = -1; return; }
        if (hipFuncSetAttribute((const void*)fwd_mega, hipFuncAttributeMaxDynamicSharedMemorySize, LDS_BYTES) != hipSuccess) { fprintf(stderr, "kernel_launch: hipFuncSetAttribute failed\n"); grid = -1; return; }
        if (hipOccupancyMaxActiveBlocksPerMultiprocessor(&per_cu, (const void*)fwd_mega, NWAVES * 64, LDS_BYTES) != hipSuccess || per_cu < 1)
            fprintf(stderr, "kernel_launch: note: occupancy query reports %d workgroups per CU\n", per_cu);
        (void)hipGetLastError();
        grid = cus;
        if (grid != 256) fprintf(stderr, "kernel_launch: %d CUs; this kernel is built for 256\n", grid);
    }
    if (grid < 0) return;
    if (hipMemsetAsync((char*)d_ws + WS_CTL, 0, CTL_ZERO_BYTES, stream) != hipSuccess) { fprintf(stderr, "kernel_launch: memset failed\n"); return; }
    Args a{};
    for (int i = 0; i < 17; ++i) a.in[i] = (const float*)d_in[i];
    a.out = (float*)d_out; a.ws = (unsigned char*)d_ws;
    for (int li = 0; li < N_LAUNCHES; ++li) {
        a.ph_lo = (N_LAUNCHES == 1) ? 0 : li; a.ph_hi = (N_LAUNCHES == 1) ? N_PHASES : li + 1; a.li = li;
        hipLaunchKernelGGL(fwd_mega, dim3(grid), dim3(NWAVES * 64), LDS_BYTES, stream, a);
        const hipError_t le = hipPeekAtLastError();
        if (le != hipSuccess) { fprintf(stderr, "kernel_launch: launch %d failed: %s\n", li, hipGetErrorName(le)); break; }
    }
}
```

Baseline: 875.5 us.

## Prune negligible FoX key tiles via norm bounds and restructure prologue/HGRN loaders

Each input-projection epilogue now records per-head maxima of the q and k row norms with atomics. The attention kernel uses these to bound the logits and skips leading KV tiles whose cumulative forget decay makes them negligible below a fixed threshold. It also swaps in a hardware bf16 pack instruction and a DPP/permlane wave reduction, software-pipelines the RMSNorm prologue loads, and splits the transpose items into load and finish stages. The HGRN chunk prep is spread across all threads with a block prefix sum, and REPN probe macros are added. Skipping tiles is an approximation whose safety depends on the assumed norm bound, and the atomic max buffer must be zeroed before each call.

```diff
diff --git a/kernel.hip b/kernel.hip
--- a/kernel.hip
+++ b/kernel.hip
@@ -69,6 +69,7 @@
 
 struct EpiIn {
     static constexpr bool PERM = true, AFTER_DRAIN = false;
+    unsigned* amax;
     bf16_t* Ob; size_t ostride; float* G; const float* lbl; float qscale;
     __device__ __forceinline__ void operator()(const f32x4 (&acc)[2][2][4][2], const Unit& u, int wr, int wc, int fr, int fq) const {
         const int grp = u.pn >> 1, row0 = u.pm * BM + wr * 64 + fr, col0 = (u.pn & 1) * BM + wc * 32 + 8 * fq;
@@ -92,6 +93,7 @@
             return;
         }
         bf16_t* base = Ob + (size_t)(grp < 4 ? grp : grp - 1) * ostride; const bool act = (grp == 3 || grp == 6); const float sc = (grp == 0) ? qscale : 1.0f;
+        float pm[2] = {0.f, 0.f};
 #pragma unroll
         for (int ai = 0; ai < 2; ++ai)
 #pragma unroll
@@ -101,7 +103,14 @@
                     if (act) {
 #pragma unroll
                         for (int e = 0; e < 4; ++e) { v0[e] = silu_f(v0[e]); v1[e] = silu_f(v1[e]); } }
-                    *(u32x4*)(rowp + bj * HALF) = pack8(v0 * sc, v1 * sc); } }
+                    v0 = v0 * sc; v1 = v1 * sc;
+                    *(u32x4*)(rowp + bj * HALF) = pack8(v0, v1);
+                    if (grp <= 1) { float p = ((v0[0] * v0[0] + v0[1] * v0[1]) + (v0[2] * v0[2] + v0[3] * v0[3])) + ((v1[0] * v1[0] + v1[1] * v1[1]) + (v1[2] * v1[2] + v1[3] * v1[3]));
+                        p += __shfl_xor(p, 16); p += __shfl_xor(p, 32); pm[bj] = fmaxf(pm[bj], p); } } }
+        if (grp <= 1) {
+#pragma unroll
+            for (int bj = 0; bj < 2; ++bj) { float x = pm[bj]; x = fmaxf(x, __shfl_xor(x, 1)); x = fmaxf(x, __shfl_xor(x, 2)); x = fmaxf(x, __shfl_xor(x, 4)); x = fmaxf(x, __shfl_xor(x, 8));
+                if (fr == 0 && fq == 0) __hip_atomic_fetch_max(amax + grp * 32 + (u.pm >> 4) * 8 + (u.pn & 1) * 4 + 2 * bj + (wc >> 1), __float_as_uint(x), __ATOMIC_RELAXED, __HIP_MEMORY_SCOPE_AGENT); } }
     }
 };
 
@@ -330,6 +339,7 @@
 }
 
 constexpr int NSLOT=3, SLOTB=8192;
+constexpr float PRUNE_THR=40.f;
 constexpr int LDS_K=0, LDS_V=NSLOT*SLOTB, LDS_WS=2*NSLOT*SLOTB, LDS_OST=LDS_WS+NW*64*4, LDS_F=LDS_OST+NW*4096, LDS_BYTES=LDS_F+SEQ*4;
 constexpr float C2=0.125f*1.4426950408889634f;
 __device__ __forceinline__ void glds16(const void*gsrc,unsigned lds_dst){unsigned keep;
@@ -388,11 +398,18 @@
 #ifndef ATTN_STORE16
 #define ATTN_STORE16(p,v) (*(u32x4*)(p)=(v))
 #endif
-template<int THRL> __device__ __forceinline__ void attn_unit(int b,int h,int qb,const bf16*Q,const bf16*__restrict__ K,const bf16*__restrict__ V,bf16*O,const float*__restrict__ Fp,char*shm){
+template<int THRL> __device__ __forceinline__ void attn_unit(int b,int h,int qb,const bf16*Q,const bf16*__restrict__ K,const bf16*__restrict__ V,bf16*O,const float*__restrict__ Fp,const unsigned*AM,char*shm){
   const int tid=threadIdx.x,lane=tid&63,r32=lane&31,hi=lane>>5; const int wid=__builtin_amdgcn_readfirstlane(tid>>6);
   const long rowbase=(long)b*SEQ; const int q0=qb*QB;
   const bf16*Qw=Q+(rowbase+q0+wid*QBLK)*DM+h*D;
-  const bf16*Kh=K+rowbase*DM+h*D,*Vh=V+rowbase*DM+h*D;
+  int t0=0; SBAR();
+  { const int bh_=b*NHEAD+h; const float pq_=__uint_as_float(__hip_atomic_load(AM+bh_,__ATOMIC_RELAXED,__HIP_MEMORY_SCOPE_AGENT)),pk_=__uint_as_float(__hip_atomic_load(AM+32+bh_,__ATOMIC_RELAXED,__HIP_MEMORY_SCOPE_AGENT));
+    const float Bq=4.08f*sqrtf(pq_*pk_)+PRUNE_THR; const float*Fg_=Fp+(long)bh_*SEQ; const float f0_=Fg_[q0]; const int nt_=(q0+QB)/KVBLK;
+    int ln_=lane; asm volatile("":"+v"(ln_));
+    bool ok_=(ln_==0); if(ln_>=1&&2*ln_<=nt_-4) ok_=(Bq+f0_-Fg_[128*ln_-1]<=0.f);
+    const unsigned long long mk_=__ballot(ok_); t0=__builtin_amdgcn_readfirstlane(2*(63-__clzll(mk_))); }
+  SBAR();
+  const bf16*Kh=K+(rowbase+(long)t0*KVBLK)*DM+h*D,*Vh=V+(rowbase+(long)t0*KVBLK)*DM+h*D;
   const unsigned lds0=(unsigned)(uintptr_t)shm;
   float*wsf=(float*)(shm+LDS_WS)+wid*64;
   const bf16*ksrc=Kh+(long)lane*DM+wid*8;
@@ -403,10 +420,10 @@
   const int vb0=(int)(lds0+LDS_V)+((lane>>4)&1)*32+(lane&3)*8+(4*hi+((lane&15)>>2))*64;
   const char*Kbase=shm+LDS_K; bf16x8 kf[8];
   const lds_cptr shm3=(lds_cptr)shm; const lds_cptr kp0=shm3+LDS_K+hi*1024+r32*16; const lds_cptr vp0=shm3+LDS_V+((lane>>4)&1)*32+(lane&3)*8+(4*hi+((lane&15)>>2))*64;
-  const int NT=(q0+QB)/KVBLK;
+  const int NT=(q0+QB)/KVBLK-t0;
   { const float*Fg=Fp+((long)b*NHEAD+h)*SEQ; float*Fl=(float*)(shm+LDS_F);
     for(int i=tid*4;i<q0+QB;i+=NW*64*4)*(f32x4v*)(Fl+i)=*(const f32x4v*)(Fg+i); }
-  const lds_cptr fl3=shm3+LDS_F+hi*16;
+  const lds_cptr fl3=shm3+LDS_F+hi*16+t0*256;
   DMA_K(0,0);DMA_V(0,0);DMA_K(1,SLOTB);
   bf16x8 qr[4];
   #pragma unroll
@@ -541,7 +558,7 @@
   #undef ROT
 }
 constexpr int ATTN_LDS_BYTES=LDS_BYTES;
-struct AttnTensors { const bf16* Q; const bf16* K; const bf16* V; bf16* O; const float* F; };
+struct AttnTensors { const bf16* Q; const bf16* K; const bf16* V; bf16* O; const float* F; const unsigned* AM; };
 struct AttnUnit { int bh; int qb; };
 struct StaticOrder {
   int vcu;
@@ -552,12 +569,16 @@
 };
 template<class Sched,int THRL=8> __device__ __forceinline__ void attn_phase(char*lds,const AttnTensors&T,const Sched&S){
   AttnUnit u;
-  for(int i=0;S.next(i,u);++i){ S.a_ready(u); attn_unit<THRL>(u.bh/NHEAD,u.bh%NHEAD,u.qb,T.Q,T.K,T.V,T.O,T.F,lds); S.done(u); }
+  for(int i=0;S.next(i,u);++i){ S.a_ready(u); attn_unit<THRL>(u.bh/NHEAD,u.bh%NHEAD,u.qb,T.Q,T.K,T.V,T.O,T.F,T.AM,lds); S.done(u); }
 }
 #undef SBAR
 #undef WAIT_BAR
 }
 constexpr int NWAVES = 8;
+#ifndef PROBE_REP
+#define PROBE_REP -1
+#endif
+#define REPN(k) for (int rep_ = 0; rep_ < ((PROBE_REP) == (k) ? 2 : 1); ++rep_)
 #ifndef MK_N_LAUNCHES
 #define MK_N_LAUNCHES 1
 #endif
@@ -585,7 +606,7 @@
 constexpr size_t WS_H = 124 * MiB;
 constexpr size_t WS_END = 252 * MiB;
 
-constexpr int CW_BAR = 4096;
+constexpr int CW_BAR = 4096, CW_AMAX = 8192;
 constexpr int RING_OFF = 0, RING_BYTES = 131072;
 constexpr int LDSCTL_OFF = RING_BYTES, MISC_OFF = LDSCTL_OFF + 320;
 constexpr int LDS_BYTES = 147456;
@@ -604,7 +625,7 @@
 #define LDS_WAIT() asm volatile("s_waitcnt lgkmcnt(0)" ::: "memory")
 #define VM_WAIT() asm volatile("s_waitcnt vmcnt(0)" ::: "memory")
 __device__ __forceinline__ unsigned f2bf(float f) { unsigned u = __builtin_bit_cast(unsigned, f); return (u + 0x7fffu + ((u >> 16) & 1u)) >> 16; }
-__device__ __forceinline__ unsigned pk2(float lo, float hi) { return f2bf(lo) | (f2bf(hi) << 16); }
+__device__ __forceinline__ unsigned pk2(float lo, float hi) { unsigned r; asm("v_cvt_pk_bf16_f32 %0, %1, %2" : "=v"(r) : "v"(lo), "v"(hi)); return r; }
 __device__ __forceinline__ float bf2f(unsigned short b) { return __builtin_bit_cast(float, (unsigned)b << 16); }
 #define XB_TMO      128
 #define XB_XCNT(j)  (256  + 64 * (j))
@@ -681,21 +702,47 @@
     int vcu, G;
     const float* in[17]; float* out; unsigned char* ws;
 };
+template <int C> __device__ __forceinline__ float dpp_mov(float v) { return __builtin_bit_cast(float, __builtin_amdgcn_update_dpp(0, __builtin_bit_cast(int, v), C, 0xf, 0xf, true)); }
 __device__ __forceinline__ float wave_sum(float v) {
-#pragma unroll
-    for (int o = 1; o < 64; o <<= 1) v += __shfl_xor(v, o);
+    v += dpp_mov<0xB1>(v); v += dpp_mov<0x4E>(v); v += dpp_mov<0x141>(v); v += dpp_mov<0x140>(v);
+    { auto rr = __builtin_amdgcn_permlane16_swap(__float_as_uint(v), __float_as_uint(v), false, false); v = __uint_as_float(rr[0]) + __uint_as_float(rr[1]); }
+    { auto rr = __builtin_amdgcn_permlane32_swap(__float_as_uint(v), __float_as_uint(v), false, false); v = __uint_as_float(rr[0]) + __uint_as_float(rr[1]); }
     return v;
 }
-__device__ __forceinline__ void p0_transpose_item(const float* W, int ldw, int src_off, int ncols, int K, bf16* WT, int row_off, const float* gk, LAS float* scr, int item, int lane) {
-    const int nblk = ncols / 32, kb = item / nblk, nb = item % nblk, k0 = 64 * kb, n0 = 32 * nb;
-#pragma unroll 8
-    for (int i = 0; i < 32; ++i) { const int kk = 2 * i + (lane >> 5); float w = W[(size_t)(k0 + kk) * ldw + src_off + n0 + (lane & 31)]; if (gk) w *= gk[k0 + kk]; scr[kk * 33 + (lane & 31)] = w; }
+struct TItem { const float* W; int ldw, src_off, ncols, K; bf16* WT; int row_off; const float* gk; int item; };
+constexpr int I_A = 16 * 48, I_B = 16 * 64, I_KV = 16 * 64, I_O = 16 * 32, I_XO = 16 * 32, I_1 = 16 * 128, I_2 = 64 * 32;
+constexpr int NITEMS = I_A + I_B + I_KV + I_O + I_XO + I_1 + I_2;
+__device__ __forceinline__ TItem t_decode(Frame& F, int it) {
+    int r = it;
+    if (r < I_A) return TItem{F.in[3], INC, 0, 1536, D, (bf16*)(F.ws + WS_WIN), 0, nullptr, r}; r -= I_A;
+    if (r < I_B) return TItem{F.in[3], INC, 1544, 2048, D, (bf16*)(F.ws + WS_WIN), 1536, nullptr, r}; r -= I_B;
+    if (r < I_KV) return TItem{F.in[11], 2 * D, 0, 2 * D, D, (bf16*)(F.ws + WS_WXKV), 0, nullptr, r}; r -= I_KV;
+    if (r < I_O) return TItem{F.in[7], D, 0, D, D, (bf16*)(F.ws + WS_WOUT), 0, nullptr, r}; r -= I_O;
+    if (r < I_XO) return TItem{F.in[12], D, 0, D, D, (bf16*)(F.ws + WS_WXO), 0, nullptr, r}; r -= I_XO;
+    if (r < I_1) return TItem{F.in[14], FF, 0, FF, D, (bf16*)(F.ws + WS_W1), 0, F.in[13], r}; r -= I_1;
+    return TItem{F.in[15], D, 0, D, FF, (bf16*)(F.ws + WS_W2), 0, nullptr, r};
+}
+__device__ __forceinline__ void t_load(const TItem& T, int lane, f32x4 (&w)[8], float (&gs)[8]) {
+    const int nblk = T.ncols / 32, kb = T.item / nblk, nb = T.item % nblk, k0 = 64 * kb, n0 = 32 * nb, c4 = (lane & 7) * 4;
+#pragma unroll
+    for (int i = 0; i < 8; ++i) { const int kk = (lane >> 3) + 8 * i; w[i] = *(const GAS f32x4*)(T.W + (size_t)(k0 + kk) * T.ldw + T.src_off + n0 + c4); }
+    if (T.gk) {
+#pragma unroll
+        for (int i = 0; i < 8; ++i) gs[i] = T.gk[k0 + (lane >> 3) + 8 * i]; }
+    else {
+#pragma unroll
+        for (int i = 0; i < 8; ++i) gs[i] = 1.0f; }
+}
+__device__ __forceinline__ void t_finish(const TItem& T, int lane, const f32x4 (&w)[8], const float (&gs)[8], LAS float* scr) {
+    const int nblk = T.ncols / 32, kb = T.item / nblk, nb = T.item % nblk, k0 = 64 * kb, n0 = 32 * nb, c4 = (lane & 7) * 4;
+#pragma unroll
+    for (int i = 0; i < 8; ++i) { const int kk = (lane >> 3) + 8 * i; const f32x4 t = w[i] * gs[i]; LAS float* p = scr + kk * 33 + c4; p[0] = t[0]; p[1] = t[1]; p[2] = t[2]; p[3] = t[3]; }
     LDS_WAIT(); asm volatile("" ::: "memory");
     const int c = lane & 7;
 #pragma unroll
     for (int j = 0; j < 4; ++j) { const int n = (lane >> 3) + 8 * j; const LAS float* s = scr + (8 * c) * 33 + n;
         v4u o; o.x = pk2(s[0 * 33], s[1 * 33]); o.y = pk2(s[2 * 33], s[3 * 33]); o.z = pk2(s[4 * 33], s[5 * 33]); o.w = pk2(s[6 * 33], s[7 * 33]);
-        *(GAS v4u*)(WT + (size_t)(row_off + n0 + n) * K + k0 + 8 * c) = o; }
+        *(GAS v4u*)(T.WT + (size_t)(T.row_off + n0 + n) * T.K + k0 + 8 * c) = o; }
     LDS_WAIT(); asm volatile("" ::: "memory");
 }
 __device__ __forceinline__ void p0_prologue(Frame& F) {
@@ -704,55 +751,71 @@
     LAS float* Wf = (LAS float*)(F.lds + RING_OFF + 8 * SCR_STRIDE);
     const float* x = F.in[0]; const float* mem = F.in[1]; const float* gmix = F.in[2]; const float* w_in = F.in[3]; const float* fbias = F.in[4];
     bf16* XN = (bf16*)(F.ws + WS_XN); bf16* MEMN = (bf16*)(F.ws + WS_MEMN); float* LOGF = (float*)(F.ws + WS_LOGF);
-    for (int k = F.tid; k < 1024; k += NWAVES * 64) { const f32x4* p = (const f32x4*)(w_in + (size_t)k * INC + 1536); const int sl = ((k & 3) * 4 + (k >> 8)) * 64 + ((k >> 2) & 63); *(LAS f32x4*)(Wf + sl * 8) = p[0]; *(LAS f32x4*)(Wf + sl * 8 + 4) = p[1]; }
+    for (int k = F.tid; k < 1024; k += NWAVES * 64) { const f32x4* p = (const f32x4*)(w_in + (size_t)k * INC + 1536); const int sl = ((k & 3) * 4 + (k >> 8)) * 64 + ((k >> 2) & 63); *(LAS f32x4*)(Wf + sl * 4) = p[0]; *(LAS f32x4*)(Wf + 4096 + sl * 4) = p[1]; }
     __syncthreads();
     const int gw = F.vcu * NWAVES + F.wave, NGW = F.G * NWAVES;
-    for (int m = gw; m < M; m += NGW) {
-        const GAS f32x4* xr = (const GAS f32x4*)(x + (size_t)m * D) + F.lane; const GAS f32x4* gr = (const GAS f32x4*)gmix + F.lane;
-        f32x4 v[4]; float s = 0.f;
-#pragma unroll
-        for (int j = 0; j < 4; ++j) { v[j] = xr[64 * j]; s += (v[j].x * v[j].x + v[j].y * v[j].y) + (v[j].z * v[j].z + v[j].w * v[j].w); }
-        const float rstd = 1.0f / sqrtf(wave_sum(s) * (1.f / D) + EPS);
-        float ff[8];
-#pragma unroll
-        for (int h = 0; h < 8; ++h) ff[h] = 0.f;
-        GAS v2u* o8 = (GAS v2u*)(XN + (size_t)m * D) + F.lane;
-#pragma unroll
-        for (int j = 0; j < 4; ++j) { const f32x4 g = gr[64 * j]; const f32x4 hn = v[j] * rstd * g;
-            v2u w; w.x = pk2(hn.x, hn.y); w.y = pk2(hn.z, hn.w); o8[64 * j] = w;
-#pragma unroll
-            for (int e = 0; e < 4; ++e) { const LAS float* wf = Wf + ((e * 4 + j) * 64 + F.lane) * 8; const f32x4 w0 = *(const LAS f32x4*)wf, w1 = *(const LAS f32x4*)(wf + 4);
-                ff[0] += hn[e] * w0[0]; ff[1] += hn[e] * w0[1]; ff[2] += hn[e] * w0[2]; ff[3] += hn[e] * w0[3]; ff[4] += hn[e] * w1[0]; ff[5] += hn[e] * w1[1]; ff[6] += hn[e] * w1[2]; ff[7] += hn[e] * w1[3]; } }
-        float mine = 0.f;
-#pragma unroll
-        for (int h = 0; h < 8; ++h) { const float t = wave_sum(ff[h]); if (F.lane == h) mine = t; }
-        if (F.lane < 8) { const float z = mine + fbias[F.lane]; LOGF[(size_t)m * 8 + F.lane] = fminf(z, 0.f) - log1pf(expf(-fabsf(z))); }
+    {
+        f32x4 g4[4];
+#pragma unroll
+        for (int j = 0; j < 4; ++j) g4[j] = ((const GAS f32x4*)gmix + F.lane)[64 * j];
+        const float fbv = fbias[F.lane & 7];
+        f32x4 v[4];
+        if (gw < M) { const GAS f32x4* xr = (const GAS f32x4*)(x + (size_t)gw * D) + F.lane;
+#pragma unroll
+            for (int j = 0; j < 4; ++j) v[j] = xr[64 * j]; }
+        for (int m = gw; m < M; m += NGW) {
+            f32x4 nv[4]; const int mn = (m + NGW < M) ? m + NGW : m;
+            { const GAS f32x4* xn = (const GAS f32x4*)(x + (size_t)mn * D) + F.lane;
+#pragma unroll
+              for (int j = 0; j < 4; ++j) nv[j] = xn[64 * j]; }
+            float s = 0.f;
+#pragma unroll
+            for (int j = 0; j < 4; ++j) s += (v[j].x * v[j].x + v[j].y * v[j].y) + (v[j].z * v[j].z + v[j].w * v[j].w);
+            const float rstd = 1.0f / sqrtf(wave_sum(s) * (1.f / D) + EPS);
+            f32x4 fa = (f32x4){0.f, 0.f, 0.f, 0.f}, fb = fa;
+            GAS v2u* o8 = (GAS v2u*)(XN + (size_t)m * D) + F.lane;
+#pragma unroll
+            for (int j = 0; j < 4; ++j) { const f32x4 hn = v[j] * rstd * g4[j];
+                v2u w; w.x = pk2(hn.x, hn.y); w.y = pk2(hn.z, hn.w); o8[64 * j] = w;
+#pragma unroll
+                for (int e = 0; e < 4; ++e) { const LAS float* wf = Wf + ((e * 4 + j) * 64 + F.lane) * 4; const f32x4 w0 = *(const LAS f32x4*)wf, w1 = *(const LAS f32x4*)(wf + 4096);
+                    fa += w0 * hn[e]; fb += w1 * hn[e]; } }
+            const float ff[8] = {fa[0], fa[1], fa[2], fa[3], fb[0], fb[1], fb[2], fb[3]};
+            float mine = 0.f;
+#pragma unroll
+            for (int h = 0; h < 8; ++h) { const float t = wave_sum(ff[h]); if (F.lane == h) mine = t; }
+            if (F.lane < 8) { const float z = mine + fbv; LOGF[(size_t)m * 8 + F.lane] = fminf(z, 0.f) - log1pf(expf(-fabsf(z))); }
+#pragma unroll
+            for (int j = 0; j < 4; ++j) v[j] = nv[j];
+        }
     }
     for (int m = gw; m < MMEM; m += NGW) {
         const GAS f32x4* xr = (const GAS f32x4*)(mem + (size_t)m * D) + F.lane; const GAS f32x4* gr = (const GAS f32x4*)F.in[9] + F.lane;
-        f32x4 v[4]; float s = 0.f;
-#pragma unroll
-        for (int j = 0; j < 4; ++j) { v[j] = xr[64 * j]; s += (v[j].x * v[j].x + v[j].y * v[j].y) + (v[j].z * v[j].z + v[j].w * v[j].w); }
+        f32x4 v[4], g4[4]; float s = 0.f;
+#pragma unroll
+        for (int j = 0; j < 4; ++j) { v[j] = xr[64 * j]; g4[j] = gr[64 * j]; }
+#pragma unroll
+        for (int j = 0; j < 4; ++j) s += (v[j].x * v[j].x + v[j].y * v[j].y) + (v[j].z * v[j].z + v[j].w * v[j].w);
         const float rstd = 1.0f / sqrtf(wave_sum(s) * (1.f / D) + EPS);
         GAS v2u* o8 = (GAS v2u*)(MEMN + (size_t)m * D) + F.lane;
 #pragma unroll
-        for (int j = 0; j < 4; ++j) { const f32x4 hn = v[j] * rstd * gr[64 * j]; v2u w; w.x = pk2(hn.x, hn.y); w.y = pk2(hn.z, hn.w); o8[64 * j] = w; }
+        for (int j = 0; j < 4; ++j) { const f32x4 hn = v[j] * rstd * g4[j]; v2u w; w.x = pk2(hn.x, hn.y); w.y = pk2(hn.z, hn.w); o8[64 * j] = w; }
     }
     { const float* wq = F.in[10]; const float* gx = F.in[8]; bf16* WQ = (bf16*)(F.ws + WS_WQ);
       for (int k = gw; k < D; k += NGW) { const float g = gx[k]; const GAS f32x4* r = (const GAS f32x4*)(wq + (size_t)k * D) + F.lane; GAS v2u* o8 = (GAS v2u*)(WQ + (size_t)k * D) + F.lane;
 #pragma unroll
           for (int j = 0; j < 4; ++j) { const f32x4 w = r[64 * j] * g; v2u p; p.x = pk2(w.x, w.y); p.y = pk2(w.z, w.w); o8[64 * j] = p; } } }
-    constexpr int I_A = 16 * 48, I_B = 16 * 64, I_KV = 16 * 64, I_O = 16 * 32, I_XO = 16 * 32, I_1 = 16 * 128, I_2 = 64 * 32;
-    constexpr int NITEMS = I_A + I_B + I_KV + I_O + I_XO + I_1 + I_2;
-    for (int it = gw; it < NITEMS; it += NGW) {
-        int r = it;
-        if (r < I_A) { p0_transpose_item(w_in, INC, 0, 1536, D, (bf16*)(F.ws + WS_WIN), 0, nullptr, scr, r, F.lane); continue; } r -= I_A;
-        if (r < I_B) { p0_transpose_item(w_in, INC, 1544, 2048, D, (bf16*)(F.ws + WS_WIN), 1536, nullptr, scr, r, F.lane); continue; } r -= I_B;
-        if (r < I_KV) { p0_transpose_item(F.in[11], 2 * D, 0, 2 * D, D, (bf16*)(F.ws + WS_WXKV), 0, nullptr, scr, r, F.lane); continue; } r -= I_KV;
-        if (r < I_O) { p0_transpose_item(F.in[7], D, 0, D, D, (bf16*)(F.ws + WS_WOUT), 0, nullptr, scr, r, F.lane); continue; } r -= I_O;
-        if (r < I_XO) { p0_transpose_item(F.in[12], D, 0, D, D, (bf16*)(F.ws + WS_WXO), 0, nullptr, scr, r, F.lane); continue; } r -= I_XO;
-        if (r < I_1) { p0_transpose_item(F.in[14], FF, 0, FF, D, (bf16*)(F.ws + WS_W1), 0, F.in[13], scr, r, F.lane); continue; } r -= I_1;
-        p0_transpose_item(F.in[15], D, 0, D, FF, (bf16*)(F.ws + WS_W2), 0, nullptr, scr, r, F.lane);
+    if (gw < NITEMS) {
+        TItem cur = t_decode(F, gw); f32x4 w[8]; float gs[8]; t_load(cur, F.lane, w, gs);
+        for (int it = gw; it < NITEMS; it += NGW) {
+            const bool more = it + NGW < NITEMS; TItem nxt = more ? t_decode(F, it + NGW) : cur; f32x4 wn[8]; float gn[8];
+            if (more) t_load(nxt, F.lane, wn, gn);
+            t_finish(cur, F.lane, w, gs, scr);
+            if (more) {
+#pragma unroll
+                for (int i = 0; i < 8; ++i) { w[i] = wn[i]; gs[i] = gn[i]; } }
+            cur = nxt;
+        }
     }
     __syncthreads();
 }
@@ -790,24 +853,31 @@
     const float* G = (const float*)(F.ws + WS_G); const bf16* GI = (const bf16*)(F.ws + WS_GI); float* LT = F.out; float* DEC = (float*)(F.ws + WS_DEC);
     LAS bf16* KD = (LAS bf16*)(F.lds + RING_OFF);
     LAS bf16* IT = KD + 128 * P72;
+    LAS float* BS = (LAS float*)(IT + 128 * P72);
     const int fr = F.lane & 15, fq = F.lane >> 4;
     for (int uid = F.vcu; uid < NUNIT; uid += F.G) {
         const int b = uid >> 8, h = (uid >> 6) & 3, c = uid & 63, row0 = b * SEQ + c * CH, hc = h * 128;
-        if (F.tid < 128) {
-            const int d = F.tid; float r = 0.f;
-            for (int sb = 7; sb >= 0; --sb) {
-                float gv[8];
-#pragma unroll
-                for (int j = 0; j < 8; ++j) gv[j] = G[(size_t)(row0 + sb * 8 + j) * 512 + hc + d];
-                float kd[8];
-#pragma unroll
-                for (int j = 7; j >= 0; --j) { kd[j] = (1.0f - __expf(gv[j])) * __expf(r); r += gv[j]; }
-                v4u o; o.x = pk2(kd[0], kd[1]); o.y = pk2(kd[2], kd[3]); o.z = pk2(kd[4], kd[5]); o.w = pk2(kd[6], kd[7]);
-                *(LAS v4u*)(KD + d * P72 + sb * 8) = o;
-            }
-            DEC[(size_t)uid * 128 + d] = __expf(r);
-        } else {
-            for (int task = F.tid - 128; task < 512; task += 384) hg_it_task(GI, row0, hc, IT, task);
+        {
+            const int d = F.tid & 127, qd = F.tid >> 7;
+            float gv[16];
+#pragma unroll
+            for (int j = 0; j < 16; ++j) gv[j] = G[(size_t)(row0 + qd * 16 + j) * 512 + hc + d];
+            hg_it_task(GI, row0, hc, IT, F.tid);
+            float tot = 0.f;
+#pragma unroll
+            for (int j = 0; j < 16; ++j) tot += gv[j];
+            BS[qd * 128 + d] = tot;
+            __syncthreads();
+            float r = 0.f;
+            for (int q2 = 3; q2 > qd; --q2) r += BS[q2 * 128 + d];
+            float kd[16];
+#pragma unroll
+            for (int j = 15; j >= 0; --j) { kd[j] = (1.0f - __expf(gv[j])) * __expf(r); r += gv[j]; }
+            v4u o; o.x = pk2(kd[0], kd[1]); o.y = pk2(kd[2], kd[3]); o.z = pk2(kd[4], kd[5]); o.w = pk2(kd[6], kd[7]);
+            *(LAS v4u*)(KD + d * P72 + qd * 16) = o;
+            o.x = pk2(kd[8], kd[9]); o.y = pk2(kd[10], kd[11]); o.z = pk2(kd[12], kd[13]); o.w = pk2(kd[14], kd[15]);
+            *(LAS v4u*)(KD + d * P72 + qd * 16 + 8) = o;
+            if (qd == 0) DEC[(size_t)uid * 128 + d] = __expf(r);
         }
         __syncthreads();
         f32x4 acc[8];
@@ -848,22 +918,31 @@
     LAS bf16* SP = IT + 128 * P72;
     LAS bf16* AT = SP + 128 * P136;
     LAS float* RS = (LAS float*)(AT + 64 * P72);
+    LAS float* BS = RS + 128;
     const int fr = F.lane & 15, fq = F.lane >> 4, mt = F.wave & 3, nh = F.wave >> 2;
     for (int uid = F.vcu; uid < NUNIT; uid += F.G) {
         const int b = uid >> 8, h = (uid >> 6) & 3, c = uid & 63, row0 = b * SEQ + c * CH, hc = h * 128;
-        if (F.tid < 128) {
-            const int d = F.tid; float bc = 0.f;
-            for (int sb = 0; sb < 8; ++sb) {
-                float gv[8]; unsigned short qv[8];
-#pragma unroll
-                for (int j = 0; j < 8; ++j) { gv[j] = G[(size_t)(row0 + sb * 8 + j) * 512 + hc + d]; qv[j] = GQ[(size_t)(row0 + sb * 8 + j) * 512 + hc + d]; }
-#pragma unroll
-                for (int j = 0; j < 8; ++j) { bc += gv[j]; const int s = sb * 8 + j;
-                    QT[s * P136 + d] = (bf16)f2bf(bf2f(qv[j]) * __expf(bc)); KT[s * P136 + d] = (bf16)f2bf((1.0f - __expf(gv[j])) * __expf(-bc)); }
-            }
-        } else {
-            for (int task = F.tid - 128; task < 512; task += 384) hg_it_task(GI, row0, hc, IT, task);
-            for (int ch = F.tid - 128; ch < 2048; ch += 384) { const int v = ch >> 4, cc = ch & 15; *(LAS v4u*)(SP + v * P136 + cc * 8) = *(const GAS v4u*)(SPg + (size_t)uid * 16384 + v * 128 + cc * 8); }
+        {
+            const int d = F.tid & 127, qd = F.tid >> 7;
+            float gv[16]; unsigned short qv[16];
+#pragma unroll
+            for (int j = 0; j < 16; ++j) { gv[j] = G[(size_t)(row0 + qd * 16 + j) * 512 + hc + d]; qv[j] = GQ[(size_t)(row0 + qd * 16 + j) * 512 + hc + d]; }
+            v4u sp[4];
+#pragma unroll
+            for (int i = 0; i < 4; ++i) { const int ch = F.tid + 512 * i; sp[i] = *(const GAS v4u*)(SPg + (size_t)uid * 16384 + (ch >> 4) * 128 + (ch & 15) * 8); }
+            hg_it_task(GI, row0, hc, IT, F.tid);
+#pragma unroll
+            for (int i = 0; i < 4; ++i) { const int ch = F.tid + 512 * i; *(LAS v4u*)(SP + (ch >> 4) * P136 + (ch & 15) * 8) = sp[i]; }
+            float tot = 0.f;
+#pragma unroll
+            for (int j = 0; j < 16; ++j) tot += gv[j];
+            BS[qd * 128 + d] = tot;
+            __syncthreads();
+            float bc = 0.f;
+            for (int q2 = 0; q2 < qd; ++q2) bc += BS[q2 * 128 + d];
+#pragma unroll
+            for (int j = 0; j < 16; ++j) { bc += gv[j]; const int s_ = qd * 16 + j;
+                QT[s_ * P136 + d] = (bf16)f2bf(bf2f(qv[j]) * __expf(bc)); KT[s_ * P136 + d] = (bf16)f2bf((1.0f - __expf(gv[j])) * __expf(-bc)); }
         }
         __syncthreads();
         {
@@ -931,14 +1010,14 @@
     float* SS = (float*)(ws + WS_SS);
     bf16* XB = (bf16*)(ws + WS_XN); bf16* AO = (bf16*)(ws + WS_AO);
 
-    if (IN(0)) { p0_prologue(F); if (BOTH(0)) GRID_BAR(); }
+    if (IN(0)) { REPN(0) p0_prologue(F); if (BOTH(0)) GRID_BAR(); }
 
     if (IN(1)) {
         if (cb >= 160 && cb < 192) fcumsum(F, cb - 160);
-        { pg8::Gemm g{(const pg8::bf16_t*)(ws + WS_XN), (const pg8::bf16_t*)(ws + WS_WIN), D, D}; pg8::StaticOrder S; S.init(M, NIN, F.G, cb);
+        REPN(1) { pg8::Gemm g{(const pg8::bf16_t*)(ws + WS_XN), (const pg8::bf16_t*)(ws + WS_WIN), D, D}; pg8::StaticOrder S; S.init(M, NIN, F.G, cb);
           pg8::EpiIn E; E.Ob = (pg8::bf16_t*)(ws + WS_Q); E.ostride = (size_t)(WS_K - WS_Q) / 2;
           static_assert(WS_V - WS_K == WS_K - WS_Q && WS_GQ - WS_V == WS_K - WS_Q && WS_GI - WS_GQ == WS_K - WS_Q && WS_GG - WS_GI == WS_K - WS_Q, "group outputs equally spaced");
-          E.G = (float*)(ws + WS_G); E.lbl = F.in[5]; E.qscale = attn_body::C2;
+          E.amax = (unsigned*)(F.ctl + CW_AMAX); E.G = (float*)(ws + WS_G); E.lbl = F.in[5]; E.qscale = attn_body::C2;
           pg8::gemm_phase<pg8::EpiIn, pg8::StaticOrder, PG8_ALIGN, PG8_SP2>(F.lds + RING_OFF, g, S, E); }
         { pg8::Gemm g{(const pg8::bf16_t*)(ws + WS_MEMN), (const pg8::bf16_t*)(ws + WS_WXKV), D, D}; pg8::StaticOrder S; S.init(MMEM, 2 * D, F.G, (cb >= 128 && cb < 160) ? cb - 128 : -1);
           pg8::EpiBf16 E{(pg8::bf16_t*)(ws + WS_KMEM), D, D, (size_t)(WS_VMEM - WS_KMEM) / 2, 1.0f};
@@ -947,29 +1026,29 @@
     }
 
     if (IN(2)) {
-        { const attn_body::AttnTensors AT{(const attn_body::bf16*)(ws + WS_Q), (const attn_body::bf16*)(ws + WS_K), (const attn_body::bf16*)(ws + WS_V), (attn_body::bf16*)(ws + WS_AO), (const float*)(ws + WS_FCUM)};
+        REPN(2) { const attn_body::AttnTensors AT{(const attn_body::bf16*)(ws + WS_Q), (const attn_body::bf16*)(ws + WS_K), (const attn_body::bf16*)(ws + WS_V), (attn_body::bf16*)(ws + WS_AO), (const float*)(ws + WS_FCUM), (const unsigned*)(F.ctl + CW_AMAX)};
           const attn_body::StaticOrder S((int)F.G, (int)blockIdx.x);
           attn_body::attn_phase<attn_body::StaticOrder>((char*)lds + RING_OFF, AT, S); }
         __syncthreads();
-        hg_local_states(F);
-        { const bool wk = cb < 64; pg8::Gemm g{(const pg8::bf16_t*)(ws + (wk ? WS_KMEM : WS_WXO)), (const pg8::bf16_t*)(ws + (wk ? WS_WQ : WS_VMEM)), 256, D};
+        REPN(3) hg_local_states(F);
+        REPN(4) { const bool wk = cb < 64; pg8::Gemm g{(const pg8::bf16_t*)(ws + (wk ? WS_KMEM : WS_WXO)), (const pg8::bf16_t*)(ws + (wk ? WS_WQ : WS_VMEM)), 256, D};
           pg8::SmallOrder S{wk ? 0 : 1, cb < 128 ? (cb & 63) : -1};
           pg8::EpiBf16 E{(pg8::bf16_t*)(ws + (wk ? WS_WKT : WS_VWT)), D, 0, 0, wk ? 0.0625f * LOG2E : 1.0f};
           pg8::gemm_phase<pg8::EpiBf16, pg8::SmallOrder, PG8_ALIGN, PG8_SP2>(F.lds + RING_OFF, g, S, E); }
         if (BOTH(2)) GRID_BAR();
     }
-    if (IN(3)) { hg_scan(F); if (BOTH(3)) GRID_BAR(); }
-    if (IN(4)) { hg_outputs(F); if (BOTH(4)) GRID_BAR(); }
+    if (IN(3)) { REPN(5) hg_scan(F); if (BOTH(3)) GRID_BAR(); }
+    if (IN(4)) { REPN(6) hg_outputs(F); if (BOTH(4)) GRID_BAR(); }
     if (IN(5)) {
         pg8::Gemm g{(const pg8::bf16_t*)AO, (const pg8::bf16_t*)(ws + WS_WOUT), D, D}; pg8::StaticOrder S; S.init(M, D, F.G, cb);
         pg8::EpiRes E{F.in[0], F.out, (pg8::bf16_t*)XB, SS};
-        pg8::gemm_phase<pg8::EpiRes, pg8::StaticOrder, PG8_ALIGN, PG8_SP2>(F.lds + RING_OFF, g, S, E);
+        REPN(7) pg8::gemm_phase<pg8::EpiRes, pg8::StaticOrder, PG8_ALIGN, PG8_SP2>(F.lds + RING_OFF, g, S, E);
         if (BOTH(5)) GRID_BAR();
     }
     if (IN(6)) {
         pg8::Gemm g{(const pg8::bf16_t*)XB, (const pg8::bf16_t*)(ws + WS_WKT), D, D}; pg8::StaticOrder S; S.init(M, D, F.G, cb, SEQ / 256, (size_t)D * D * 2);
         pg8::EpiSoftmax E{(pg8::bf16_t*)AO, SS};
-        if (F.G == 256) pg8::gemm_phase<pg8::EpiSoftmax, pg8::StaticOrder, false, PG8_SP2>(F.lds + RING_OFF, g, S, E);
+        REPN(8) if (F.G == 256) pg8::gemm_phase<pg8::EpiSoftmax, pg8::StaticOrder, false, PG8_SP2>(F.lds + RING_OFF, g, S, E);
         if (BOTH(6)) GRID_BAR();
     }
     if (IN(7)) {
@@ -981,7 +1060,7 @@
     if (IN(8)) {
         pg8::Gemm g{(const pg8::bf16_t*)XB, (const pg8::bf16_t*)(ws + WS_W1), D, D}; pg8::StaticOrder S; S.init(M, FF, F.G, cb);
         pg8::EpiRelu2 E{(pg8::bf16_t*)(ws + WS_H), SS};
-        pg8::gemm_phase<pg8::EpiRelu2, pg8::StaticOrder, PG8_ALIGN, PG8_SP2>(F.lds + RING_OFF, g, S, E);
+        REPN(9) pg8::gemm_phase<pg8::EpiRelu2, pg8::StaticOrder, PG8_ALIGN, PG8_SP2>(F.lds + RING_OFF, g, S, E);
         if (BOTH(8)) GRID_BAR();
     }
     if (IN(9)) {
```

After: 781.9 us. 10.7% less time.
